# Optimization experiments

Hardware: AMD Instinct MI355X
Metric: run time of the kernel (lower is better)

## Reference

```python
"""One inference step (prompt group + sample group, shared weights) of a Hymba-style hybrid decoder.

Each layer (pre-RMSNorm, plain residual adds):
  h += 0.5 * SwiGLU_1(rmsnorm(h))                       (macaron half-step FFN)
  u  = rmsnorm(h) @ w_in                                (one combined input projection, columns partitioned
                                                        among the HGRN2 head group and the Mamba-2 head group)
  HGRN2 group (4 heads, key/value dim 128): f = lb + (1-lb) sigmoid(u_f), k = 1 - f, v = u_i, q = silu(u_q),
        S_t = diag(f_t) S_{t-1} + k_t v_t^T, o_t = S_t^T q_t (chunkwise), per-head RMSNorm * silu(u_g)
  Mamba-2 group (8 heads of dim 64, 2 B/C groups, state 128): causal depthwise conv(4) + SiLU on x/B/C,
        SSD chunked scan h_t = exp(dt_t A) h_{t-1} + dt_t x_t B_t^T, y_t = h_t C_t + D x_t,
        grouped RMSNorm(y * silu(z))
  h += concat(hgrn_out, ssm_out) @ w_out                (one output projection)
  h += 0.5 * SwiGLU_2(rmsnorm(h))                       (macaron half-step FFN)
Final RMSNorm. 16 learned meta tokens are prepended to prompt sequences and dropped from y_prompt.

Inputs:
  x_prompt   (BATCH, SEQ, D_MODEL)
  x_sample   (DEC_BATCH, DEC_SEQ, D_MODEL)
  state_hgrn (DEPTH, DEC_BATCH, HG_HEADS, HG_HEAD_DIM, HG_HEAD_DIM)   HGRN2 matrix state
  state_ssm  (DEPTH, DEC_BATCH, SSM_HEADS, SSM_HEAD_DIM, SSM_STATE)   Mamba-2 SSM state
  state_conv (DEPTH, DEC_BATCH, CONV_WIDTH-1, CONV_DIM)               last raw (pre-conv) x/B/C rows
Returns the tuple:
  (y_prompt    (BATCH, SEQ, D_MODEL),
   y_sample    (DEC_BATCH, DEC_SEQ, D_MODEL),
   hgrn_prompt (DEPTH, BATCH, HG_HEADS, HG_HEAD_DIM, HG_HEAD_DIM),
   ssm_prompt  (DEPTH, BATCH, SSM_HEADS, SSM_HEAD_DIM, SSM_STATE),
   conv_prompt (DEPTH, BATCH, CONV_WIDTH-1, CONV_DIM),
   hgrn_sample (DEPTH, DEC_BATCH, HG_HEADS, HG_HEAD_DIM, HG_HEAD_DIM),
   ssm_sample  (DEPTH, DEC_BATCH, SSM_HEADS, SSM_HEAD_DIM, SSM_STATE),
   conv_sample (DEPTH, DEC_BATCH, CONV_WIDTH-1, CONV_DIM))
"""
import math, functools
import jax, jax.numpy as jnp
from jax import lax


D_MODEL = 1024
BATCH = 8
SEQ = 2048
DEPTH = 1
DEC_BATCH = 128
DEC_SEQ = 1

N_META = 16
D_MIX = D_MODEL
HG_WIDTH = D_MIX // 2
HG_HEAD_DIM = 128
HG_HEADS = HG_WIDTH // HG_HEAD_DIM
HG_CHUNK = 64
SSM_WIDTH = D_MIX - HG_WIDTH
SSM_HEAD_DIM = 64
SSM_HEADS = SSM_WIDTH // SSM_HEAD_DIM
SSM_GROUPS = 2
SSM_STATE = 128
SSM_CHUNK = 128
CONV_WIDTH = 4
CONV_DIM = SSM_WIDTH + 2 * SSM_GROUPS * SSM_STATE
D_FF = 2816
D_IN_PROJ = 4 * HG_WIDTH + SSM_WIDTH + CONV_DIM + SSM_HEADS
SPLITS = (HG_WIDTH, 2 * HG_WIDTH, 3 * HG_WIDTH, 4 * HG_WIDTH,
          4 * HG_WIDTH + SSM_WIDTH, 4 * HG_WIDTH + SSM_WIDTH + CONV_DIM)
EPS = 1e-6


def rmsnorm(x, w):
    xf = x.astype(jnp.float32)
    y = xf * lax.rsqrt(jnp.mean(xf * xf, axis=-1, keepdims=True) + EPS)
    return (y * w.astype(jnp.float32)).astype(x.dtype)


def swiglu(x, wg, wu, wd):
    return (jax.nn.silu(x @ wg) * (x @ wu)) @ wd


def forget_lower_bound(lb_logits, layer):
    return jnp.cumsum(jax.nn.softmax(lb_logits.astype(jnp.float32), axis=0), axis=0)[layer]


def hgrn2_chunked(q, k, v, logf, s0, chunk):
    bsz, seqlen, nh, _ = q.shape
    dv = v.shape[-1]
    n = seqlen // chunk

    def to_chunks(t):
        return jnp.moveaxis(t.reshape((bsz, n, chunk) + t.shape[2:]), 1, 0)

    causal = jnp.tril(jnp.ones((chunk, chunk), dtype=bool))[None, :, :, None, None]

    def step(s, inp):
        qc, kc, vc, lc = inp
        b = jnp.cumsum(lc, axis=1)
        decay = jnp.exp(jnp.where(causal, b[:, :, None] - b[:, None, :], -jnp.inf))
        scores = jnp.einsum('bthk,bshk,btshk->bhts', qc, kc, decay)
        o = (jnp.einsum('bhts,bshv->bthv', scores, vc)
             + jnp.einsum('bthk,bhkv->bthv', qc * jnp.exp(b), s))
        b_last = b[:, -1]
        s = (s * jnp.exp(b_last)[..., None]
             + jnp.einsum('bshk,bshv->bhkv', kc * jnp.exp(b_last[:, None] - b), vc))
        return s, o

    s, o = lax.scan(step, s0, (to_chunks(q), to_chunks(k), to_chunks(v), to_chunks(logf)))
    return jnp.moveaxis(o, 0, 1).reshape(bsz, seqlen, nh, dv), s


def ssd_chunked(x, dt, bm, cm, h0, chunk, a_neg):
    bsz, seqlen, nh, hp = x.shape
    ng, ns = bm.shape[2], bm.shape[3]
    rep = nh // ng
    n = seqlen // chunk

    def to_chunks(t):
        return jnp.moveaxis(t.reshape((bsz, n, chunk) + t.shape[2:]), 1, 0)

    causal = jnp.tril(jnp.ones((chunk, chunk), dtype=bool))
    a_g = a_neg.reshape(ng, rep)

    def step(h, inp):
        xc, dtc, bc, cc = inp
        cum = jnp.cumsum(dtc * a_g, axis=1)
        cum_t = jnp.moveaxis(cum, 1, -1)
        seg = jnp.exp(jnp.where(causal, cum_t[..., :, None] - cum_t[..., None, :], -jnp.inf))
        cb = jnp.einsum('btgn,bsgn->bgts', cc, bc)
        y = jnp.einsum('bgts,bgrts,bsgr,bsgrp->btgrp', cb, seg, dtc, xc)
        y = y + jnp.einsum('btgn,bgrpn,btgr->btgrp', cc, h, jnp.exp(cum))
        last = cum[:, -1]
        h = (h * jnp.exp(last)[..., None, None]
             + jnp.einsum('bsgn,bsgr,bsgrp->bgrpn', bc, dtc * jnp.exp(last[:, None] - cum), xc))
        return h, y

    xg = x.reshape(bsz, seqlen, ng, rep, hp)
    dtg = dt.reshape(bsz, seqlen, ng, rep)
    h, y = lax.scan(step, h0.reshape(bsz, ng, rep, hp, ns),
                    (to_chunks(xg), to_chunks(dtg), to_chunks(bm), to_chunks(cm)))
    return jnp.moveaxis(y, 0, 1).reshape(bsz, seqlen, nh, hp), h.reshape(bsz, nh, hp, ns)


def run_segments(scan_fn, chunk, segs, state, *seqs):
    outs = []
    off = 0
    for n in segs:
        o, state = scan_fn(*[s[:, off:off + n] for s in seqs], state, math.gcd(n, chunk))
        outs.append(o)
        off += n
    return jnp.concatenate(outs, axis=1), state


def causal_conv(xbc, buf, w, b):
    xp = jnp.concatenate([buf, xbc], axis=1)
    seqlen = xbc.shape[1]
    out = b + xp[:, 0:seqlen] * w[0]
    for j in range(1, CONV_WIDTH):
        out = out + xp[:, j:j + seqlen] * w[j]
    return jax.nn.silu(out), xp[:, xp.shape[1] - (CONV_WIDTH - 1):]


def decoder_layer(h, segs, s_hg, s_ssm, s_conv, lb, n1, w1g, w1u, w1d, nm, w_in, hg_norm,
                  conv_w, conv_b, dt_bias, a_log, d_skip, ssm_norm, w_out, n2, w2g, w2u, w2d):
    f32 = jnp.float32
    bsz, seqlen, _ = h.shape
    h = h + 0.5 * swiglu(rmsnorm(h, n1), w1g, w1u, w1d)
    u = rmsnorm(h, nm) @ w_in
    q, fz, iv, g, z, xbc, dt_raw = jnp.split(u, SPLITS, axis=-1)

    fz = fz.astype(f32)
    logf = jnp.log(lb + (1.0 - lb) * jax.nn.sigmoid(fz))
    kk = (1.0 - lb) * jax.nn.sigmoid(-fz)
    hg_shape = (bsz, seqlen, HG_HEADS, HG_HEAD_DIM)
    o_hg, s_hg = run_segments(hgrn2_chunked, HG_CHUNK, segs, s_hg.astype(f32),
                              jax.nn.silu(q.astype(f32)).reshape(hg_shape), kk.reshape(hg_shape),
                              iv.astype(f32).reshape(hg_shape), logf.reshape(hg_shape))
    o_hg = o_hg * lax.rsqrt(jnp.mean(o_hg * o_hg, axis=-1, keepdims=True) + EPS)
    o_hg = o_hg.reshape(bsz, seqlen, HG_WIDTH) * hg_norm.astype(f32) * jax.nn.silu(g.astype(f32))

    xbc_act, conv_buf = causal_conv(xbc.astype(f32), s_conv.astype(f32), conv_w.astype(f32), conv_b.astype(f32))
    xs, bm, cm = jnp.split(xbc_act, (SSM_WIDTH, SSM_WIDTH + SSM_GROUPS * SSM_STATE), axis=-1)
    xs = xs.reshape(bsz, seqlen, SSM_HEADS, SSM_HEAD_DIM)
    bm = bm.reshape(bsz, seqlen, SSM_GROUPS, SSM_STATE)
    cm = cm.reshape(bsz, seqlen, SSM_GROUPS, SSM_STATE)
    dt = jax.nn.softplus(dt_raw.astype(f32) + dt_bias.astype(f32))
    a_neg = -jnp.exp(a_log.astype(f32))
    y, s_ssm = run_segments(functools.partial(ssd_chunked, a_neg=a_neg), SSM_CHUNK, segs,
                            s_ssm.astype(f32), xs, dt, bm, cm)
    y = y + d_skip.astype(f32)[:, None] * xs
    yz = (y.reshape(bsz, seqlen, SSM_WIDTH) * jax.nn.silu(z.astype(f32))).reshape(bsz, seqlen, SSM_GROUPS, -1)
    yz = yz * lax.rsqrt(jnp.mean(yz * yz, axis=-1, keepdims=True) + EPS)
    yz = yz.reshape(bsz, seqlen, SSM_WIDTH) * ssm_norm.astype(f32)

    mix = jnp.concatenate([o_hg, yz], axis=-1).astype(h.dtype) @ w_out
    h = h + mix
    h = h + 0.5 * swiglu(rmsnorm(h, n2), w2g, w2u, w2d)
    return h, s_hg, s_ssm, conv_buf


def setup_inputs(seed: int = 0) -> dict:
    key = jax.random.key(seed)
    ks = jax.random.split(key, 32)
    f32 = jnp.float32

    def nrm(k, shape, scale):
        return scale * jax.random.normal(k, shape, f32)

    L = DEPTH
    dt0 = jnp.exp(jax.random.uniform(ks[20], (L, SSM_HEADS), f32, math.log(1e-3), math.log(1e-1)))
    return {
        'x_prompt': nrm(ks[0], (BATCH, SEQ, D_MODEL), 1.0),
        'x_sample': nrm(ks[1], (DEC_BATCH, DEC_SEQ, D_MODEL), 1.0),
        'state_hgrn': nrm(ks[2], (L, DEC_BATCH, HG_HEADS, HG_HEAD_DIM, HG_HEAD_DIM), 0.3),
        'state_ssm': nrm(ks[3], (L, DEC_BATCH, SSM_HEADS, SSM_HEAD_DIM, SSM_STATE), 0.1),
        'state_conv': nrm(ks[4], (L, DEC_BATCH, CONV_WIDTH - 1, CONV_DIM), 1.0),
        'meta_tokens': nrm(ks[5], (N_META, D_MODEL), 1.0),
        'lb_logits': nrm(ks[6], (L + 1, HG_WIDTH), 0.5),
        'norm_ffn1': 1.0 + nrm(ks[7], (L, D_MODEL), 0.02),
        'w_ffn1_gate': nrm(ks[8], (L, D_MODEL, D_FF), D_MODEL ** -0.5),
        'w_ffn1_up': nrm(ks[9], (L, D_MODEL, D_FF), D_MODEL ** -0.5),
        'w_ffn1_down': nrm(ks[10], (L, D_FF, D_MODEL), D_FF ** -0.5),
        'norm_mix': 1.0 + nrm(ks[11], (L, D_MODEL), 0.02),
        'w_in': nrm(ks[12], (L, D_MODEL, D_IN_PROJ), D_MODEL ** -0.5),
        'hg_norm': 1.0 + nrm(ks[13], (L, HG_WIDTH), 0.02),
        'conv_w': nrm(ks[14], (L, CONV_WIDTH, CONV_DIM), CONV_WIDTH ** -0.5),
        'conv_b': nrm(ks[15], (L, CONV_DIM), 0.01),
        'dt_bias': dt0 + jnp.log(-jnp.expm1(-dt0)),
        'a_log': jnp.log(jax.random.uniform(ks[21], (L, SSM_HEADS), f32, 1.0, 16.0)),
        'd_skip': 1.0 + nrm(ks[16], (L, SSM_HEADS), 0.1),
        'ssm_norm': 1.0 + nrm(ks[17], (L, SSM_WIDTH), 0.02),
        'w_out': nrm(ks[18], (L, D_MIX, D_MODEL), D_MIX ** -0.5),
        'norm_ffn2': 1.0 + nrm(ks[19], (L, D_MODEL), 0.02),
        'w_ffn2_gate': nrm(ks[22], (L, D_MODEL, D_FF), D_MODEL ** -0.5),
        'w_ffn2_up': nrm(ks[23], (L, D_MODEL, D_FF), D_MODEL ** -0.5),
        'w_ffn2_down': nrm(ks[24], (L, D_FF, D_MODEL), D_FF ** -0.5),
        'norm_final': 1.0 + nrm(ks[25], (D_MODEL,), 0.02),
    }


def reference(x_prompt, x_sample, state_hgrn, state_ssm, state_conv, meta_tokens, lb_logits,
              norm_ffn1, w_ffn1_gate, w_ffn1_up, w_ffn1_down, norm_mix, w_in, hg_norm, conv_w, conv_b,
              dt_bias, a_log, d_skip, ssm_norm, w_out, norm_ffn2, w_ffn2_gate, w_ffn2_up, w_ffn2_down,
              norm_final):
    f32 = jnp.float32
    bp, seq_p, _ = x_prompt.shape
    seq_s = x_sample.shape[1]
    meta = jnp.broadcast_to(meta_tokens.astype(x_prompt.dtype)[None], (bp, N_META, D_MODEL))
    hp = jnp.concatenate([meta, x_prompt], axis=1)
    hs = x_sample
    hg_p, ssm_p, conv_p, hg_s, ssm_s, conv_s = [], [], [], [], [], []
    for l in range(DEPTH):
        lb = forget_lower_bound(lb_logits, l)
        w = (norm_ffn1[l], w_ffn1_gate[l], w_ffn1_up[l], w_ffn1_down[l], norm_mix[l], w_in[l], hg_norm[l],
             conv_w[l], conv_b[l], dt_bias[l], a_log[l], d_skip[l], ssm_norm[l], w_out[l],
             norm_ffn2[l], w_ffn2_gate[l], w_ffn2_up[l], w_ffn2_down[l])
        hp, a, b, c = decoder_layer(
            hp, (N_META, seq_p),
            jnp.zeros((bp, HG_HEADS, HG_HEAD_DIM, HG_HEAD_DIM), f32),
            jnp.zeros((bp, SSM_HEADS, SSM_HEAD_DIM, SSM_STATE), f32),
            jnp.zeros((bp, CONV_WIDTH - 1, CONV_DIM), f32),
            lb, *w)
        hg_p.append(a)
        ssm_p.append(b)
        conv_p.append(c)
        hs, a, b, c = decoder_layer(hs, (seq_s,), state_hgrn[l], state_ssm[l], state_conv[l], lb, *w)
        hg_s.append(a)
        ssm_s.append(b)
        conv_s.append(c)
    y_prompt = rmsnorm(hp[:, N_META:], norm_final)
    y_sample = rmsnorm(hs, norm_final)
    dt_out = x_prompt.dtype
    hgrn_prompt = jnp.stack(hg_p).astype(dt_out)
    ssm_prompt = jnp.stack(ssm_p).astype(dt_out)
    conv_prompt = jnp.stack(conv_p).astype(dt_out)
    hgrn_sample = jnp.stack(hg_s).astype(dt_out)
    ssm_sample = jnp.stack(ssm_s).astype(dt_out)
    conv_sample = jnp.stack(conv_s).astype(dt_out)
    return (y_prompt, y_sample, hgrn_prompt, ssm_prompt, conv_prompt, hgrn_sample, ssm_sample, conv_sample)
```

## Files before the change

kernel.hip:

```cpp
#include <hip/hip_runtime.h>
#include <cstdio>
#include <cstdint>
namespace pg8 {
#define PG8_LAS __attribute__((address_space(3)))
typedef unsigned short bf16_t;
typedef short bf16x8 __attribute__((ext_vector_type(8)));
typedef float f32x4 __attribute__((ext_vector_type(4)));
typedef unsigned u32x4 __attribute__((ext_vector_type(4)));
constexpr int BM = 256, BK = 64, HALF = 128, HTB = HALF * BK * 2  , STAGE_BYTES = 8 * HTB, NXCD = 8, WGM = 8;

__host__ __device__ __forceinline__ int lds_byte(int r, int c) { const int st = (r >> 4) * 2 + (c >> 5), rr = r & 15, cc = c & 31, ob = rr * 64 + cc * 2; return st * 1024 + (ob ^ (((ob >> 9) & 1) << 5)); }
__host__ __device__ __forceinline__ void stage_rc(int b, int& R, int& C) { const int st = b / 1024, sb = b % 1024, swz = sb ^ (((sb >> 9) & 1) << 5); R = (st >> 1) * 16 + swz / 64; C = (st & 1) * 32 + (swz % 64) / 2; }
__host__ __device__ __forceinline__ int perm32(int rho) { const int n = rho >> 4, i = rho & 15; return 8 * (i >> 2) + 4 * n + (i & 3); }

struct Unit { int pm, pn, k0, nt, kind, slot; };
struct Gemm { const bf16_t* A; const bf16_t* Bt; int M, N, K, lda; };

struct MixOrder {
    int nM, nN, nwg, G, c, ppu, npieces, rounds, wgm;
    __host__ __device__ __forceinline__ void init(int nM_, int N, int K, int G_, int c_, int split, int wgm_) { wgm = wgm_; nM = nM_; nN = N / BM; nwg = nM * nN; G = G_; c = c_; ppu = K / (2 * BK); npieces = split ? nN * ppu : 0; rounds = (nwg + G - 1) / G; }
    __host__ __device__ __forceinline__ bool next(int i, Unit& u) const {
        if (i >= rounds) { const int p = (i - rounds) * G + c; if (p >= npieces) return false; u.pm = nM; u.pn = p / ppu; u.k0 = 2 * (p % ppu); u.nt = 2; u.kind = 1; u.slot = p; return true; }
        const long L = (long)i * G + c; if (L >= nwg) return false;
        int wgid = (int)L; { const int q = nwg / NXCD, r = nwg % NXCD, xcd = wgid % NXCD, off = wgid / NXCD; wgid = (xcd < r ? xcd * (q + 1) : r * (q + 1) + (xcd - r) * q) + off; }
        const int nig = wgm * nN, gid = wgid / nig, fm = gid * wgm, gsz = (nM - fm) < wgm ? (nM - fm) : wgm;
        u.pm = fm + ((wgid % nig) % gsz); u.pn = (wgid % nig) / gsz; u.k0 = 0; u.nt = 2 * ppu; u.kind = 0; u.slot = 0; return true;
    }
};

__device__ __forceinline__ unsigned cvt_pk_bf16(float lo, float hi) { unsigned r; asm volatile("v_cvt_pk_bf16_f32 %0, %1, %2" : "=v"(r) : "v"(lo), "v"(hi)); return r; }
typedef float f32x2 __attribute__((ext_vector_type(2)));
constexpr float EPSN = 1e-6f;
__device__ __forceinline__ float row_rstd(const float* SS, int row) {
    const f32x4* p = (const f32x4*)(SS + (size_t)row * 16);
    const f32x4 a = p[0], b = p[1], c = p[2], d = p[3];
    const float s = (((a[0] + a[1]) + (a[2] + a[3])) + ((b[0] + b[1]) + (b[2] + b[3]))) + (((c[0] + c[1]) + (c[2] + c[3])) + ((d[0] + d[1]) + (d[2] + d[3])));
    return __builtin_amdgcn_rsqf(s * (1.0f / 1024.0f) + EPSN);
}
__device__ __forceinline__ float silu_f(float x) { return x * __builtin_amdgcn_rcpf(1.0f + __expf(-x)); }
typedef unsigned u32x2 __attribute__((ext_vector_type(2)));

struct EpiSwiglu {
    static constexpr bool PERM = true, AFTER_DRAIN = false;
    bf16_t* H; const float* RSTD; int ldh, nkt;
    __device__ __forceinline__ void operator()(const f32x4 (&acc)[2][2][4][2], const Unit& u, int wr, int wc, int fr, int fq) const {
        const int row0 = u.pm * BM + wr * 64 + fr, col0 = u.pn * 128 + wc * 32 + 8 * fq;
        float rs8[8];
#pragma unroll
        for (int i = 0; i < 8; ++i) rs8[i] = RSTD[row0 + (i >> 2) * HALF + (i & 3) * 16];
#pragma unroll
        for (int ai = 0; ai < 2; ++ai)
#pragma unroll
            for (int m = 0; m < 4; ++m) {
                const int row = row0 + ai * HALF + m * 16;
                const float rs = rs8[ai * 4 + m];
                float h[8];
#pragma unroll
                for (int n = 0; n < 2; ++n)
#pragma unroll
                    for (int j = 0; j < 4; ++j) { const float g = acc[ai][0][m][n][j] * rs, up = acc[ai][1][m][n][j] * rs; h[n * 4 + j] = silu_f(g) * up; }
                u32x4 w; w.x = cvt_pk_bf16(h[0], h[1]); w.y = cvt_pk_bf16(h[2], h[3]); w.z = cvt_pk_bf16(h[4], h[5]); w.w = cvt_pk_bf16(h[6], h[7]);
                if (ldh) *(u32x4*)(H + (size_t)row * ldh + col0) = w;
                else *(u32x4*)(H + ((size_t)((row >> 8) * nkt + (col0 >> 6)) * 256 + (row & 255)) * 64 + (col0 & 63)) = w;
            }
    }
};

struct EpiResid {
    static constexpr bool PERM = false, AFTER_DRAIN = false;
    const bf16_t* RB; float* D0;
    const float* RX; float* DX;
    bf16_t* HB; float* SS; float scale; unsigned long long* gran;
    __device__ __forceinline__ void operator()(const f32x4 (&acc)[2][2][4][2], const Unit& u, int wr, int wc, int fr, int fq) const {
        const int col0 = u.pn * BM + wc * 32 + 4 * fq;
        if (u.pm < 64) {
            const bf16_t* rb = RB + (size_t)u.pm * BM * 1024; float* db = D0 ? D0 + (size_t)u.pm * BM * 1024 : nullptr;
            u32x2 rn[2][2];
            { const size_t off0 = (size_t)(wr * 64 + fr) * 1024 + col0;
#pragma unroll
              for (int bj = 0; bj < 2; ++bj)
#pragma unroll
                  for (int n = 0; n < 2; ++n) rn[bj][n] = *(const u32x2*)(rb + off0 + bj * HALF + n * 16); }
#pragma unroll
            for (int ai = 0; ai < 2; ++ai)
#pragma unroll
                for (int m = 0; m < 4; ++m) {
                    int lrow = ai * HALF + wr * 64 + m * 16 + fr;
                    asm volatile("" : "+v"(lrow));
                    const size_t off = (size_t)lrow * 1024 + col0;
                    u32x2 rc[2][2];
#pragma unroll
                    for (int bj = 0; bj < 2; ++bj)
#pragma unroll
                        for (int n = 0; n < 2; ++n) rc[bj][n] = rn[bj][n];
                    if (ai * 4 + m < 7) { const int nx = ai * 4 + m + 1; int lnx = (nx >> 2) * HALF + wr * 64 + (nx & 3) * 16 + fr; asm volatile("" : "+v"(lnx));
                        const size_t offn = (size_t)lnx * 1024 + col0;
#pragma unroll
                        for (int bj = 0; bj < 2; ++bj)
#pragma unroll
                            for (int n = 0; n < 2; ++n) rn[bj][n] = *(const u32x2*)(rb + offn + bj * HALF + n * 16); }
                    float sq = 0.f;
#pragma unroll
                    for (int bj = 0; bj < 2; ++bj)
#pragma unroll
                        for (int n = 0; n < 2; ++n) {
                            const u32x2 rr = rc[bj][n];
                            const f32x4 r = (f32x4){__builtin_bit_cast(float, rr.x << 16), __builtin_bit_cast(float, rr.x & 0xffff0000u), __builtin_bit_cast(float, rr.y << 16), __builtin_bit_cast(float, rr.y & 0xffff0000u)};
                            const f32x4 o = r + acc[ai][bj][m][n] * scale;
                            if (db) *(f32x4*)(db + off + bj * HALF + n * 16) = o;
                            sq += (o[0] * o[0] + o[1] * o[1]) + (o[2] * o[2] + o[3] * o[3]);
                            if (HB) { u32x2 w; w.x = cvt_pk_bf16(o[0], o[1]); w.y = cvt_pk_bf16(o[2], o[3]); *(u32x2*)(HB + ((size_t)u.pm * BM + lrow) * 1024 + col0 + bj * HALF + n * 16) = w; }
                        }
                    sq += __shfl_xor(sq, 16); sq += __shfl_xor(sq, 32);
                    if (fq == 0) { if (gran) __hip_atomic_store(gran + ((size_t)u.pm * BM + lrow) * 16 + u.pn * 4 + wc, (1ull << 32) | (unsigned long long)__builtin_bit_cast(unsigned, sq), __ATOMIC_RELAXED, __HIP_MEMORY_SCOPE_AGENT);
                        else SS[((size_t)u.pm * BM + lrow) * 16 + u.pn * 4 + wc] = sq; }
                    asm volatile("" ::: "memory");
                }
        } else {
#pragma unroll
            for (int ai = 0; ai < 2; ++ai)
#pragma unroll
                for (int m = 0; m < 4; ++m) {
                    int lrow = ai * HALF + wr * 64 + m * 16 + fr;
                    asm volatile("" : "+v"(lrow));
                    const size_t off = (size_t)lrow * 1024 + col0;
                    float sq = 0.f;
#pragma unroll
                    for (int bj = 0; bj < 2; ++bj)
#pragma unroll
                        for (int n = 0; n < 2; ++n) {
                            const f32x4 o = *(const f32x4*)(RX + off + bj * HALF + n * 16) + acc[ai][bj][m][n] * scale;
                            *(f32x4*)(DX + off + bj * HALF + n * 16) = o;
                            sq += (o[0] * o[0] + o[1] * o[1]) + (o[2] * o[2] + o[3] * o[3]);
                            if (HB) { u32x2 w; w.x = cvt_pk_bf16(o[0], o[1]); w.y = cvt_pk_bf16(o[2], o[3]); *(u32x2*)(HB + ((size_t)u.pm * BM + lrow) * 1024 + col0 + bj * HALF + n * 16) = w; }
                        }
                    sq += __shfl_xor(sq, 16); sq += __shfl_xor(sq, 32);
                    if (fq == 0) SS[((size_t)u.pm * BM + lrow) * 16 + u.pn * 4 + wc] = sq;
                    asm volatile("" ::: "memory");
                }
        }
    }
};

struct EpiInproj {
    static constexpr bool PERM = true, AFTER_DRAIN = false;
    const float* RSTD; bf16_t* QZ; float* FZ; bf16_t* VB; bf16_t* GB; bf16_t* XBC; float* DT;
    const float* hgn; const float* dtb; float* convp; float* convs;
    __device__ __forceinline__ void operator()(const f32x4 (&acc)[2][2][4][2], const Unit& u, int wr, int wc, int fr, int fq) const {
        const int type = u.pn;
        const int row0 = u.pm * BM + wr * 64 + fr;
        float rs8[8];
#pragma unroll
        for (int i = 0; i < 8; ++i) rs8[i] = RSTD[row0 + (i >> 2) * HALF + (i & 3) * 16];
#pragma unroll
        for (int ai = 0; ai < 2; ++ai)
#pragma unroll
            for (int m = 0; m < 4; ++m) {
                const int row = row0 + ai * HALF + m * 16;
                const float rs = rs8[ai * 4 + m];
#pragma unroll
                for (int bj = 0; bj < 2; ++bj) {
                    const int c0 = 128 * bj + 32 * wc + 8 * fq;
                    float v[8];
#pragma unroll
                    for (int n = 0; n < 2; ++n)
#pragma unroll
                        for (int j = 0; j < 4; ++j) v[n * 4 + j] = acc[ai][bj][m][n][j] * rs;
                    if (type < 2 || (type >= 8 && type < 10)) {
                        const int col = (type < 2 ? 256 * type : 512 + 256 * (type - 8)) + c0;
#pragma unroll
                        for (int j = 0; j < 8; ++j) v[j] = silu_f(v[j]);
                        u32x4 w; w.x = cvt_pk_bf16(v[0], v[1]); w.y = cvt_pk_bf16(v[2], v[3]); w.z = cvt_pk_bf16(v[4], v[5]); w.w = cvt_pk_bf16(v[6], v[7]);
                        *(u32x4*)(QZ + (size_t)row * 1024 + col) = w;
                    } else if (type < 4) {
                        const int col = 256 * (type - 2) + c0;
                        *(f32x4*)(FZ + (size_t)row * 512 + col) = (f32x4){v[0], v[1], v[2], v[3]};
                        *(f32x4*)(FZ + (size_t)row * 512 + col + 4) = (f32x4){v[4], v[5], v[6], v[7]};
                    } else if (type < 6) {
                        const int col = 256 * (type - 4) + c0;
                        u32x4 w; w.x = cvt_pk_bf16(v[0], v[1]); w.y = cvt_pk_bf16(v[2], v[3]); w.z = cvt_pk_bf16(v[4], v[5]); w.w = cvt_pk_bf16(v[6], v[7]);
                        *(u32x4*)(VB + (size_t)row * 512 + col) = w;
                    } else if (type < 8) {
                        const int col = 256 * (type - 6) + c0;
                        const f32x4 n0 = *(const f32x4*)(hgn + col), n1 = *(const f32x4*)(hgn + col + 4);
#pragma unroll
                        for (int j = 0; j < 4; ++j) { v[j] = silu_f(v[j]) * n0[j]; v[4 + j] = silu_f(v[4 + j]) * n1[j]; }
                        u32x4 w; w.x = cvt_pk_bf16(v[0], v[1]); w.y = cvt_pk_bf16(v[2], v[3]); w.z = cvt_pk_bf16(v[4], v[5]); w.w = cvt_pk_bf16(v[6], v[7]);
                        *(u32x4*)(GB + (size_t)row * 512 + col) = w;
                    } else if (type < 14) {
                        const int col = 256 * (type - 10) + c0;
                        u32x4 w; w.x = cvt_pk_bf16(v[0], v[1]); w.y = cvt_pk_bf16(v[2], v[3]); w.z = cvt_pk_bf16(v[4], v[5]); w.w = cvt_pk_bf16(v[6], v[7]);
                        *(u32x4*)(XBC + (size_t)row * 1024 + col) = w;
                        float* cs = nullptr;
                        if (row < 16384) { const int t = row & 2047; if (t >= 2045) cs = convp + ((size_t)(row >> 11) * 3 + (t - 2045)) * 1024 + col; }
                        else if (row >= 16400 && row < 16528) cs = convs + ((size_t)(row - 16400) * 3 + 2) * 1024 + col;
                        if (cs) { *(f32x4*)cs = (f32x4){v[0], v[1], v[2], v[3]}; *(f32x4*)(cs + 4) = (f32x4){v[4], v[5], v[6], v[7]}; }
                    } else {
                        if (bj == 0 && wc == 0 && fq == 0) {
                            float d[8];
#pragma unroll
                            for (int j = 0; j < 8; ++j) { const float x = v[j] + dtb[j]; d[j] = x > 20.f ? x : log1pf(__expf(x)); }
                            *(f32x4*)(DT + (size_t)row * 8) = (f32x4){d[0], d[1], d[2], d[3]};
                            *(f32x4*)(DT + (size_t)row * 8 + 4) = (f32x4){d[4], d[5], d[6], d[7]};
                        }
                    }
                }
            }
    }
};
template <class Epi, class Sched, bool ALIGN_EPI = false, bool SP2 = false>
__device__ __forceinline__ void gemm_phase(PG8_LAS unsigned char* lds, const Gemm g, const Sched& S, const Epi& E, float* slab) {
    int tid_ = threadIdx.x; asm volatile("" : "+v"(tid_));
    const int tid = tid_, wid = __builtin_amdgcn_readfirstlane(tid >> 6), lane = tid & 63, wr = wid >> 2, wc = wid & 3, fr = lane & 15, fq = lane >> 4;
    const int K = g.K;
    unsigned voffA[2], voffB[2]; int aoff, boff;
#define PG8_LANE_OFFSETS(T_) do { _Pragma("unroll") for (int i = 0; i < 2; ++i) { int R, C; stage_rc((T_) * 16 + i * 8192, R, C); const int Rb = Epi::PERM ? ((R & ~31) + perm32(R & 31)) : R; \
        voffA[i] = (unsigned)(R * (g.lda ? g.lda : BK) + C) * 2u; voffB[i] = (unsigned)(Rb * K + C) * 2u; } \
        aoff = lds_byte((((T_) >> 8) & 1) * 64 + ((T_) & 15), (((T_) >> 4) & 3) * 8); boff = lds_byte((((T_) >> 6) & 3) * 32 + ((T_) & 15), (((T_) >> 4) & 3) * 8); } while (0)
    PG8_LANE_OFFSETS(tid);
    const size_t kstep = (size_t)(BK * 2), kstepA = g.lda ? (size_t)(BK * 2) : (size_t)(BM * BK * 2);
    const size_t hstep = (size_t)HALF * K * 2, hstepA = g.lda ? (size_t)HALF * g.lda * 2 : (size_t)(HALF * BK * 2);
    const size_t tstep = 2 * hstep, tstepA = g.lda ? 2 * hstepA : (size_t)(K / BK) * (BM * BK * 2);
    const unsigned ldsw = (unsigned)wid * 1024u;
#define PG8_SA(b, h) (((b) * 2 + (h)) * HTB)
#define PG8_SB(b, h) ((4 + (b) * 2 + (h)) * HTB)
#define PG8_STAGE(bufoff, gbase, voff) do { _Pragma("unroll") for (int _i = 0; _i < 2; ++_i) \
        __builtin_amdgcn_global_load_lds((const unsigned*)((const char*)(gbase) + (voff)[_i]), (PG8_LAS unsigned*)(lds + (bufoff) + ldsw + _i * 8192), 16, 0, 0); } while (0)
#define PG8_LDA(dst, b, h) do { _Pragma("unroll") for (int m = 0; m < 4; ++m) _Pragma("unroll") for (int k = 0; k < 2; ++k) dst[m][k] = *(const PG8_LAS bf16x8*)(lds + PG8_SA(b, h) + aoff + m * 2048 + k * 1024); } while (0)
#define PG8_LDB(dst, b, h) do { _Pragma("unroll") for (int n = 0; n < 2; ++n) _Pragma("unroll") for (int k = 0; k < 2; ++k) dst[n][k] = *(const PG8_LAS bf16x8*)(lds + PG8_SB(b, h) + boff + n * 2048 + k * 1024); } while (0)
#define PG8_MMA(ai, bj, At, Bt) do { __builtin_amdgcn_s_setprio(1); _Pragma("unroll") for (int m = 0; m < 4; ++m) _Pragma("unroll") for (int n = 0; n < 2; ++n) _Pragma("unroll") for (int k = 0; k < 2; ++k) \
        acc[ai][bj][m][n] = __builtin_amdgcn_mfma_f32_16x16x32_bf16(Bt[n][k], At[m][k], acc[ai][bj][m][n], 0, 0, 0); __builtin_amdgcn_s_setprio(0); } while (0)
#define PG8_WAIT_V(n) asm volatile("s_waitcnt vmcnt(" #n ")" ::: "memory")
#define PG8_WAIT_L(n) asm volatile("s_waitcnt lgkmcnt(" #n ")" ::: "memory")
#define PG8_BAR __builtin_amdgcn_s_barrier()
#define PG8_SCHED __builtin_amdgcn_sched_barrier(0)
    Unit cur, nxt; int ui = 0;
    if (!S.next(0, cur)) return;
    f32x4 acc[2][2][4][2];
#pragma unroll
    for (int a = 0; a < 2; ++a)
#pragma unroll
        for (int b = 0; b < 2; ++b)
#pragma unroll
            for (int m = 0; m < 4; ++m)
#pragma unroll
                for (int n = 0; n < 2; ++n) acc[a][b][m][n] = (f32x4){0.f, 0.f, 0.f, 0.f};
    bf16x8 At[4][2], B0[2][2], B1[2][2];
    const char* cA = (const char*)g.A + (size_t)cur.pm * tstepA + (size_t)cur.k0 * kstepA; const char* cB = (const char*)g.Bt + (size_t)cur.pn * tstep + (size_t)cur.k0 * kstep;
    if constexpr (SP2) {
        PG8_STAGE(PG8_SB(0, 0), cB, voffB); PG8_STAGE(PG8_SB(0, 1), cB + hstep, voffB); PG8_STAGE(PG8_SA(0, 0), cA, voffA); PG8_STAGE(PG8_SA(0, 1), cA + hstepA, voffA);
        if (wr == 1) PG8_BAR;
        PG8_WAIT_V(2); PG8_BAR;
        PG8_STAGE(PG8_SB(1, 0), cB + kstep, voffB); PG8_STAGE(PG8_SA(1, 0), cA + kstepA, voffA); PG8_STAGE(PG8_SB(1, 1), cB + hstep + kstep, voffB);
        PG8_WAIT_V(6); PG8_BAR;
    } else {
        PG8_STAGE(PG8_SB(0, 0), cB, voffB); PG8_STAGE(PG8_SA(0, 0), cA, voffA); PG8_STAGE(PG8_SB(0, 1), cB + hstep, voffB); PG8_STAGE(PG8_SA(0, 1), cA + hstepA, voffA);
        if (wr == 1) PG8_BAR;
        PG8_WAIT_V(4); PG8_BAR;
        PG8_STAGE(PG8_SB(1, 0), cB + kstep, voffB); PG8_STAGE(PG8_SA(1, 0), cA + kstepA, voffA); PG8_STAGE(PG8_SB(1, 1), cB + hstep + kstep, voffB);
        PG8_WAIT_V(6); PG8_BAR;
    }
    for (;;) {
        const bool has_next = S.next(ui + 1, nxt);
        const char* nA = has_next ? (const char*)g.A + (size_t)nxt.pm * tstepA + (size_t)nxt.k0 * kstepA : cA; const char* nB = has_next ? (const char*)g.Bt + (size_t)nxt.pn * tstep + (size_t)nxt.k0 * kstep : cB;
        const int nt = cur.nt;
        for (int t = 0; t < nt; t += 2) {
            const bool last = (t == nt - 2);
            const char* a1 = cA + (size_t)(t + 1) * kstepA;
            const char* a2 = last ? nA : cA + (size_t)(t + 2) * kstepA; const char* b2 = last ? nB : cB + (size_t)(t + 2) * kstep;
            const char* a3 = a2 + kstepA; const char* b3 = b2 + kstep;
            if constexpr (SP2) {
            PG8_LDB(B0, 0, 0); PG8_LDB(B1, 0, 1); PG8_SCHED; PG8_LDA(At, 0, 0); PG8_STAGE(PG8_SA(1, 1), a1 + hstepA, voffA);
            PG8_WAIT_V(8); PG8_WAIT_L(0); PG8_BAR; PG8_MMA(0, 0, At, B0); PG8_MMA(0, 1, At, B1); PG8_BAR; PG8_SCHED;
            PG8_LDA(At, 0, 1); PG8_STAGE(PG8_SB(0, 0), b2, voffB); PG8_STAGE(PG8_SB(0, 1), b2 + hstep, voffB); PG8_STAGE(PG8_SA(0, 0), a2, voffA);
            PG8_WAIT_V(8); PG8_WAIT_L(0); PG8_BAR; PG8_MMA(1, 0, At, B0); PG8_MMA(1, 1, At, B1); PG8_BAR; PG8_SCHED;
            PG8_LDB(B0, 1, 0); PG8_LDB(B1, 1, 1); PG8_SCHED; PG8_LDA(At, 1, 0); PG8_STAGE(PG8_SA(0, 1), a2 + hstepA, voffA);
            PG8_WAIT_V(8); PG8_WAIT_L(0); PG8_BAR; PG8_MMA(0, 0, At, B0); PG8_MMA(0, 1, At, B1); PG8_BAR; PG8_SCHED;
            PG8_LDA(At, 1, 1); PG8_STAGE(PG8_SB(1, 0), b3, voffB); PG8_STAGE(PG8_SB(1, 1), b3 + hstep, voffB); PG8_STAGE(PG8_SA(1, 0), a3, voffA);
            PG8_WAIT_V(8); PG8_WAIT_L(0); PG8_BAR; PG8_MMA(1, 0, At, B0); PG8_MMA(1, 1, At, B1); PG8_BAR; PG8_SCHED;
            } else {
            PG8_LDB(B0, 0, 0); PG8_SCHED; PG8_LDA(At, 0, 0); PG8_STAGE(PG8_SA(1, 1), a1 + hstepA, voffA);
            PG8_WAIT_L(8); PG8_BAR; PG8_WAIT_L(0); PG8_MMA(0, 0, At, B0); PG8_BAR; PG8_SCHED;
            PG8_LDB(B1, 0, 1); PG8_STAGE(PG8_SB(0, 0), b2, voffB);
            PG8_BAR; PG8_WAIT_L(0); PG8_MMA(0, 1, At, B1); PG8_BAR;
            PG8_LDA(At, 0, 1); PG8_STAGE(PG8_SA(0, 0), a2, voffA);
            PG8_BAR; PG8_WAIT_L(0); PG8_MMA(1, 0, At, B0); PG8_BAR; PG8_SCHED;
            PG8_STAGE(PG8_SB(0, 1), b2 + hstep, voffB);
            PG8_WAIT_V(6); PG8_BAR; PG8_MMA(1, 1, At, B1); PG8_BAR;
            PG8_LDB(B0, 1, 0); PG8_SCHED; PG8_LDA(At, 1, 0); PG8_STAGE(PG8_SA(0, 1), a2 + hstepA, voffA);
            PG8_WAIT_L(8); PG8_BAR; PG8_WAIT_L(0); PG8_MMA(0, 0, At, B0); PG8_BAR; PG8_SCHED;
            PG8_LDB(B1, 1, 1); PG8_STAGE(PG8_SB(1, 0), b3, voffB);
            PG8_BAR; PG8_WAIT_L(0); PG8_MMA(0, 1, At, B1); PG8_BAR;
            PG8_LDA(At, 1, 1); PG8_STAGE(PG8_SA(1, 0), a3, voffA);
            PG8_BAR; PG8_WAIT_L(0); PG8_MMA(1, 0, At, B0); PG8_BAR; PG8_SCHED;
            PG8_STAGE(PG8_SB(1, 1), b3 + hstep, voffB);
            PG8_WAIT_V(6); PG8_BAR; PG8_MMA(1, 1, At, B1); PG8_BAR;
            }
        }
        if constexpr (ALIGN_EPI) { if (wr == 0) PG8_BAR; }
        if (cur.kind == 1) {
            float* sb = slab + (size_t)cur.slot * 65536;
#pragma unroll
            for (int a = 0; a < 2; ++a)
#pragma unroll
                for (int m = 0; m < 4; ++m) {
                    int lrow = a * HALF + wr * 64 + m * 16 + fr; asm volatile("" : "+v"(lrow));
                    float* rp = sb + (size_t)lrow * 256 + wc * 32 + 4 * fq;
#pragma unroll
                    for (int b = 0; b < 2; ++b)
#pragma unroll
                        for (int n = 0; n < 2; ++n) *(f32x4*)(rp + b * HALF + n * 16) = acc[a][b][m][n];
                }
        } else {
            E(acc, cur, wr, wc, fr, fq);
        }
        if (!has_next) break;
#pragma unroll
        for (int a = 0; a < 2; ++a)
#pragma unroll
            for (int b = 0; b < 2; ++b)
#pragma unroll
                for (int m = 0; m < 4; ++m)
#pragma unroll
                    for (int n = 0; n < 2; ++n) acc[a][b][m][n] = (f32x4){0.f, 0.f, 0.f, 0.f};
        cur = nxt; cA = nA; cB = nB; ++ui;
        if constexpr (ALIGN_EPI) { if (wr == 1) PG8_BAR; }
    }
    PG8_WAIT_V(0);
    if constexpr (!ALIGN_EPI) { if (wr == 0) PG8_BAR; }
    PG8_BAR;
#undef PG8_LANE_OFFSETS
#undef PG8_SA
#undef PG8_SB
#undef PG8_STAGE
#undef PG8_LDA
#undef PG8_LDB
#undef PG8_MMA
#undef PG8_WAIT_V
#undef PG8_WAIT_L
#undef PG8_BAR
#undef PG8_SCHED
}
}
constexpr int NWAVES = 8;
constexpr int D = 1024, NBATCH = 8, SEQ = 2048, NMETA = 16, NSMP = 128, FF = 2816;
constexpr int MP = NBATCH * SEQ;
constexpr int ROW_META = MP, ROW_SMP = MP + NMETA;
constexpr int M = 16640;
constexpr int NIN = 3592, NINP = 3840;
constexpr int LDH = 0;
constexpr int CH = 64, NCH = SEQ / CH;
constexpr float EPS = 1e-6f;
constexpr size_t O_YP = 0, O_YS = O_YP + (size_t)MP * D, O_HGP = O_YS + (size_t)NSMP * D, O_SSP = O_HGP + (size_t)NBATCH * 4 * 128 * 128, O_CVP = O_SSP + (size_t)NBATCH * 8 * 64 * 128,
                 O_HGS = O_CVP + (size_t)NBATCH * 3 * 1024, O_SSS = O_HGS + (size_t)NSMP * 4 * 128 * 128, O_CVS = O_SSS + (size_t)NSMP * 8 * 64 * 128, O_END = O_CVS + (size_t)NSMP * 3 * 1024;
constexpr size_t KiB = 1024, MiB = 1u << 20;
constexpr size_t WS_CTL = 0, CTL_ZERO_BYTES = 1 * MiB;
constexpr size_t WS_WGU1 = 1 * MiB, WS_WD1 = 12 * MiB, WS_WIN = 17 * MiB + 512 * KiB, WS_WOUT = 25 * MiB, WS_WGU2 = 27 * MiB, WS_WD2 = 38 * MiB;
constexpr size_t WS_HB = 44 * MiB;
constexpr size_t WS_R = 77 * MiB;
constexpr size_t WS_H = WS_R;
constexpr size_t WS_QZ = 77 * MiB;
constexpr size_t WS_FZ = 110 * MiB;
constexpr size_t WS_VB = 143 * MiB;
constexpr size_t WS_GB = 160 * MiB;
constexpr size_t WS_XBC = 177 * MiB;
constexpr size_t WS_UM = 210 * MiB;
constexpr size_t WS_DT = 243 * MiB;
constexpr size_t WS_ER = 244 * MiB, WS_EL = 245 * MiB;
constexpr size_t WS_DCY = 246 * MiB;
constexpr size_t WS_LB = 246 * MiB + 512 * KiB;
constexpr size_t WS_HX0 = 247 * MiB, WS_HX = 248 * MiB;
constexpr size_t WS_SS1 = 249 * MiB, WS_SS2 = 250 * MiB + 256 * KiB, WS_SS3 = 251 * MiB + 512 * KiB, WS_SS4 = 252 * MiB + 768 * KiB;
constexpr size_t WS_END = 256 * MiB;
constexpr size_t UTH_ENT = 128 * 128;
constexpr size_t UM_ENT = 64 * 128;
static_assert(WS_HB + (size_t)M * 1024 * 2 <= WS_R && (1024 + 4) * UTH_ENT * 2 <= (size_t)MP * D * 4, "hb / UTH (in the y_prompt output region)");
static_assert(WS_H + (size_t)M * FF * 2 <= WS_XBC && WS_QZ + (size_t)M * 2048 <= WS_FZ && WS_FZ + (size_t)M * 2048 <= WS_VB && WS_VB + (size_t)M * 1024 <= WS_GB && WS_GB + (size_t)M * 1024 <= WS_XBC, "map 1");
static_assert(WS_XBC + (size_t)M * 2048 <= WS_UM && WS_UM + (2048 + 8) * UM_ENT * 2 <= WS_DT && WS_DT + (size_t)M * 32 <= WS_ER && WS_SS4 + (size_t)M * 64 <= WS_END, "map 2");
constexpr int CW_BAR = 4096;
constexpr int RING_BYTES = 131072, LDSCTL_OFF = RING_BYTES, MISC_OFF = LDSCTL_OFF + 320, LDS_BYTES = 147456;

#define GAS __attribute__((address_space(1)))
#define LAS __attribute__((address_space(3)))
typedef unsigned short bf16;
typedef unsigned v4u __attribute__((ext_vector_type(4)));
typedef float f32x4 __attribute__((ext_vector_type(4)));
typedef float f32x16 __attribute__((ext_vector_type(16)));
typedef short bf16x8 __attribute__((ext_vector_type(8)));
typedef GAS unsigned gu32;
#define RLX_AGENT __ATOMIC_RELAXED, __HIP_MEMORY_SCOPE_AGENT
#define LDS_WAIT() asm volatile("s_waitcnt lgkmcnt(0)" ::: "memory")
#define VM_WAIT() asm volatile("s_waitcnt vmcnt(0)" ::: "memory")
typedef __bf16 bf16x2_t __attribute__((ext_vector_type(2)));
__device__ __forceinline__ unsigned pk2(float lo, float hi) { bf16x2_t v; v.x = (__bf16)lo; v.y = (__bf16)hi; return __builtin_bit_cast(unsigned, v); }
__device__ __forceinline__ unsigned f2bf(float f) { return (unsigned)__builtin_bit_cast(unsigned short, (__bf16)f); }
__device__ __forceinline__ float bf2f(unsigned short b) { return __builtin_bit_cast(float, (unsigned)b << 16); }
__device__ __forceinline__ float sigm(float x) { return __builtin_amdgcn_rcpf(1.0f + __expf(-x)); }
__device__ __forceinline__ float silu(float x) { return x * __builtin_amdgcn_rcpf(1.0f + __expf(-x)); }
#define XB_TMO      128
#define XB_XCNT(j)  (256  + 64 * (j))
#define XB_XSUB(j)  (1280 + 64 * (j))
#define XB_XGEN(j)  (2304 + 64 * (j))
#define XB_TOP      3328
#define XB_TOPGEN   3392
#define XCD_BAR_WORDS 3456
#define XB_SPIN_CAP (1u << 18)

__device__ __forceinline__ unsigned xb_ld(unsigned* p)              { return __hip_atomic_load(p, __ATOMIC_RELAXED, __HIP_MEMORY_SCOPE_AGENT); }
__device__ __forceinline__ unsigned xb_add(unsigned* p, unsigned v) { return __hip_atomic_fetch_add(p, v, __ATOMIC_RELAXED, __HIP_MEMORY_SCOPE_AGENT); }
__device__ __forceinline__ unsigned xb_xcc_id() { return (unsigned)__builtin_amdgcn_s_getreg((3 << 11) | 20) & 0xFu; }
#define XB_SPIN(cond, bar) do { unsigned _sp = 0; while (cond) { __builtin_amdgcn_s_sleep(1); \
    if ((++_sp & 255u) == 0u) { if (xb_ld(&(bar)[XB_TMO])) break; if (_sp > XB_SPIN_CAP) { atomicAdd(&(bar)[XB_TMO], 1u); break; } } } } while (0)

struct XcdBarrier {
    unsigned* bar; unsigned x;
    volatile LAS unsigned* st;
};

__device__ __forceinline__ XcdBarrier xcd_barrier_post(unsigned* bar, volatile LAS unsigned* st) {
    XcdBarrier b; b.bar = bar; b.x = xb_xcc_id(); b.st = st;
    if (threadIdx.x == 0) (void)xb_add(&bar[XB_XCNT(b.x)], 1u);
    return b;
}
__device__ __forceinline__ void xcd_barrier_complete(unsigned* bar, unsigned x, unsigned& nloc, unsigned& nx) {
    const unsigned G = gridDim.x * gridDim.y * gridDim.z;
    unsigned sum, cnt, mine, sp = 0u;
    for (;;) {
        sum = 0u; cnt = 0u; mine = 0u;
#pragma unroll
        for (unsigned j = 0; j < 16; ++j) { const unsigned c = xb_ld(&bar[XB_XCNT(j)]); sum += c; cnt += (c > 0u) ? 1u : 0u; mine = (j == x) ? c : mine; }
        if (sum == G) break;
        __builtin_amdgcn_s_sleep(1);
        if ((++sp & 255u) == 0u) { if (xb_ld(&bar[XB_TMO])) break; if (sp > XB_SPIN_CAP) { atomicAdd(&bar[XB_TMO], 1u); break; } }
    }
    nloc = mine > 0u ? mine : 1u; nx = cnt > 0u ? cnt : 1u;
}

__device__ __forceinline__ void xcd_barrier(const XcdBarrier& b) {
    asm volatile("s_waitcnt vmcnt(0)" ::: "memory");
    __syncthreads();
    if (threadIdx.x == 0) {
        unsigned* bar = b.bar;
        __builtin_amdgcn_s_waitcnt(0);
        unsigned nloc = b.st[0], nx = b.st[1];
        if (nloc == 0u) { xcd_barrier_complete(bar, b.x, nloc, nx); b.st[0] = nloc; b.st[1] = nx; }
        const unsigned old = xb_add(&bar[XB_XSUB(b.x)], 1u);
        const unsigned gen = old / nloc;
        if (old + 1u == (gen + 1u) * nloc) {
            __builtin_amdgcn_fence(__ATOMIC_RELEASE, "agent");
            asm volatile("s_waitcnt vmcnt(0)" ::: "memory");
            const unsigned og = xb_add(&bar[XB_TOP], 1u);
            const unsigned tg = og / nx;
            if (og + 1u == (tg + 1u) * nx) xb_add(&bar[XB_TOPGEN], 1u);
            else XB_SPIN(xb_ld(&bar[XB_TOPGEN]) == tg, bar);
            xb_add(&bar[XB_XGEN(b.x)], 1u);
            __builtin_amdgcn_fence(__ATOMIC_ACQUIRE, "agent");
            asm volatile("s_waitcnt vmcnt(0)" ::: "memory");
        } else {
            XB_SPIN(xb_ld(&bar[XB_XGEN(b.x)]) == gen, bar);
            __builtin_amdgcn_fence(__ATOMIC_ACQUIRE, "agent");
            asm volatile("s_waitcnt vmcnt(0)" ::: "memory");
        }
    }
    __syncthreads();
}
struct Frame {
    LAS unsigned char* lds;
    volatile LAS unsigned* MISC;
    gu32* ctl;
    int tid, lane, wave, vcu, G;
    GAS float* out; GAS unsigned char* ws;
};
#define WSP(T, off) ((T*)(F.ws + (off)))
#define OUTP(off) ((float*)(F.out + (off)))
#define UTHP ((bf16*)OUTP(O_YP))
constexpr int TAB_OFF = MISC_OFF + 256;
__device__ __forceinline__ const float* inp(const Frame& F, int k) {
    const unsigned long long v = ((const LAS unsigned long long*)(F.lds + TAB_OFF))[k];
    const unsigned lo = __builtin_amdgcn_readfirstlane((unsigned)v), hi = __builtin_amdgcn_readfirstlane((unsigned)(v >> 32));
    return (const float*)(const GAS float*)(((unsigned long long)hi << 32) | lo);
}
__device__ __forceinline__ float wave_sum(float v) {
#pragma unroll
    for (int o = 1; o < 64; o <<= 1) v += __shfl_xor(v, o);
    return v;
}
__device__ __forceinline__ float half_sum32(float v) {
#pragma unroll
    for (int o = 1; o < 32; o <<= 1) v += __shfl_xor(v, o);
    return v;
}
__device__ __forceinline__ float rowsum16(const float (&v)[16], int lane, int& rsel) {
    const bool b4 = (lane & 16) != 0, b3 = (lane & 8) != 0, b2 = (lane & 4) != 0, b1 = (lane & 2) != 0;
    float a[8], b[4], c2[2];
#pragma unroll
    for (int j = 0; j < 8; ++j) { const float t = __shfl_xor(b4 ? v[j] : v[j + 8], 16); a[j] = (b4 ? v[j + 8] : v[j]) + t; }
#pragma unroll
    for (int j = 0; j < 4; ++j) { const float t = __shfl_xor(b3 ? a[j] : a[j + 4], 8); b[j] = (b3 ? a[j + 4] : a[j]) + t; }
#pragma unroll
    for (int j = 0; j < 2; ++j) { const float t = __shfl_xor(b2 ? b[j] : b[j + 2], 4); c2[j] = (b2 ? b[j + 2] : b[j]) + t; }
    float d = (b1 ? c2[1] : c2[0]) + __shfl_xor(b1 ? c2[0] : c2[1], 2);
    d += __shfl_xor(d, 1);
    rsel = (b4 ? 8 : 0) + (b3 ? 4 : 0) + (b2 ? 2 : 0) + (b1 ? 1 : 0);
    return d;
}
__device__ __forceinline__ void tr_item(const float* W, int N, int K, int k0, int n0, const float* nw, bf16* dst, LAS float* scr, int lane) {
    float v[32];
    const int n = n0 + (lane & 31);
#pragma unroll
    for (int i = 0; i < 32; ++i) { const int kk = 2 * i + (lane >> 5); v[i] = (n < N) ? W[(size_t)(k0 + kk) * N + n] : 0.f; }
    if (nw) {
#pragma unroll
        for (int i = 0; i < 32; ++i) v[i] *= nw[k0 + 2 * i + (lane >> 5)];
    }
#pragma unroll
    for (int i = 0; i < 32; ++i) scr[(2 * i + (lane >> 5)) * 33 + (lane & 31)] = v[i];
    LDS_WAIT(); asm volatile("" ::: "memory");
    const int c = lane & 7;
#pragma unroll
    for (int j = 0; j < 4; ++j) { const int nn = (lane >> 3) + 8 * j; const LAS float* s = scr + (8 * c) * 33 + nn;
        v4u o; o.x = pk2(s[0 * 33], s[1 * 33]); o.y = pk2(s[2 * 33], s[3 * 33]); o.z = pk2(s[4 * 33], s[5 * 33]); o.w = pk2(s[6 * 33], s[7 * 33]);
        *(GAS v4u*)(dst + (size_t)nn * K + k0 + 8 * c) = o; }
    LDS_WAIT(); asm volatile("" ::: "memory");
}
constexpr int P0_I_GU = 16 * 88, P0_I_IN = 16 * 120, P0_I_OUT = 16 * 32, P0_NITEMS = 6 * P0_I_GU + P0_I_IN + P0_I_OUT, P0_ITEMS_FIRST = 2 * P0_I_GU;
__device__ __forceinline__ void p0_weight_items(Frame& F, int lo, int hi, int iw, int nw_) {
    LAS float* scr = (LAS float*)(F.lds + F.wave * 16384);
    const int lane = F.lane;
    constexpr int I_GU = P0_I_GU, I_DN = 44 * 32, I_IN = P0_I_IN;
    static_assert(I_DN == I_GU, "items");
    for (int it = lo + iw; it < hi; it += nw_) {
        int r = it;
        if (r < 6 * I_GU) {
            const int which = r / I_GU; r -= which * I_GU;
            const int ffn = which / 3, kind = which % 3;
            if (kind < 2) {
                const int kb = r / 88, nb = r % 88, n0 = 32 * nb, k0 = 64 * kb;
                const float* W = ffn ? (kind ? inp(F, 23) : inp(F, 22)) : (kind ? inp(F, 9) : inp(F, 8)); const float* nw = ffn ? inp(F, 21) : inp(F, 7);
                bf16* base = WSP(bf16, ffn ? WS_WGU2 : WS_WGU1);
                const int drow = 256 * (n0 >> 7) + (n0 & 127) + 128 * kind;
                tr_item(W, FF, 1024, k0, n0, nw, base + (size_t)drow * 1024, scr, lane);
            } else {
                const int kb = r / 32, nb = r % 32, n0 = 32 * nb, k0 = 64 * kb;
                const float* W = ffn ? inp(F, 24) : inp(F, 10);
                bf16* base = WSP(bf16, ffn ? WS_WD2 : WS_WD1);
                tr_item(W, 1024, FF, k0, n0, nullptr, base + (size_t)n0 * FF, scr, lane);
            }
            continue;
        }
        r -= 6 * I_GU;
        if (r < I_IN) { const int kb = r / 120, nb = r % 120, n0 = 32 * nb, k0 = 64 * kb;
            tr_item(inp(F, 12), NIN, 1024, k0, n0, inp(F, 11), WSP(bf16, WS_WIN) + (size_t)n0 * 1024, scr, lane); continue; }
        r -= I_IN;
        { const int kb = r / 32, nb = r % 32, n0 = 32 * nb, k0 = 64 * kb;
          tr_item(inp(F, 20), 1024, 1024, k0, n0, nullptr, WSP(bf16, WS_WOUT) + (size_t)n0 * 1024, scr, lane); }
    }
}
__device__ __forceinline__ void p0_prologue(Frame& F, int defer) {
    const int gw = F.vcu * NWAVES + F.wave, NGW = F.G * NWAVES, lane = F.lane;
    p0_weight_items(F, 0, defer ? P0_ITEMS_FIRST : P0_NITEMS, gw, NGW);
    bf16* HB = WSP(bf16, WS_HB); float* RS1 = WSP(float, WS_SS1); float* HX0 = WSP(float, WS_HX0);
    {
        const float* x0 = inp(F, 0); const float* xm = inp(F, 5); const float* xs = inp(F, 1);
#define ROWSRC(m) ((m) < MP ? x0 + (size_t)(m) * D : (m) < ROW_SMP ? xm + (size_t)((m) - ROW_META) * D : (m) < ROW_SMP + NSMP ? xs + (size_t)((m) - ROW_SMP) * D : nullptr)
        f32x4 nx[4];
        { const float* src = gw < M ? ROWSRC(gw) : nullptr;
#pragma unroll
          for (int j = 0; j < 4; ++j) nx[j] = src ? ((const GAS f32x4*)src)[lane + 64 * j] : (f32x4){0.f, 0.f, 0.f, 0.f}; }
        for (int m = gw; m < M; m += NGW) {
            f32x4 v[4]; float s = 0.f;
#pragma unroll
            for (int j = 0; j < 4; ++j) v[j] = nx[j];
            { const int mn = m + NGW; const float* src = mn < M ? ROWSRC(mn) : nullptr;
#pragma unroll
              for (int j = 0; j < 4; ++j) nx[j] = src ? ((const GAS f32x4*)src)[lane + 64 * j] : (f32x4){0.f, 0.f, 0.f, 0.f}; }
#pragma unroll
            for (int j = 0; j < 4; ++j) s += (v[j][0] * v[j][0] + v[j][1] * v[j][1]) + (v[j][2] * v[j][2] + v[j][3] * v[j][3]);
            s = wave_sum(s);
            GAS unsigned long long* o8 = (GAS unsigned long long*)(HB + (size_t)m * D) + lane;
#pragma unroll
            for (int j = 0; j < 4; ++j) o8[64 * j] = (unsigned long long)pk2(v[j][0], v[j][1]) | ((unsigned long long)pk2(v[j][2], v[j][3]) << 32);
            if (lane == 0) RS1[m] = 1.0f / sqrtf(s * (1.0f / 1024.0f) + EPS);
            if (m >= MP) {
#pragma unroll
                for (int j = 0; j < 4; ++j) ((GAS f32x4*)(HX0 + (size_t)(m - MP) * D))[lane + 64 * j] = v[j];
            }
        }
#undef ROWSRC
    }
    if (gw == 0) { float* LB = WSP(float, WS_LB); const float* l = inp(F, 6);
        for (int c = lane; c < 512; c += 64) LB[c] = 1.0f / (1.0f + __expf(l[512 + c] - l[c])); }
}
template <int ppu> __device__ __forceinline__ void fix_extra(Frame& F, int split, const float* slab, const float* RX, float* DX, bf16* HB, const float* SS, float* RSTD, float scale) {
    const int lane = F.lane;
    if (split) {
        LAS float* red = (LAS float*)F.lds;
        for (int lr = F.vcu; lr < 256; lr += F.G) {
            if (F.wave < 4) {
                const int j = F.wave;
                const float* sp = slab + (size_t)j * ppu * 65536 + (size_t)lr * 256 + 4 * lane; f32x4 sum = (f32x4){0.f, 0.f, 0.f, 0.f};
#pragma unroll
                for (int p = 0; p < ppu; ++p) sum = sum + *(const GAS f32x4*)(sp + (size_t)p * 65536);
                const f32x4 v = ((const GAS f32x4*)(RX + (size_t)lr * 1024))[lane + 64 * j] + sum * scale;
                const float ss = wave_sum((v[0] * v[0] + v[1] * v[1]) + (v[2] * v[2] + v[3] * v[3]));
                ((GAS f32x4*)(DX + (size_t)lr * 1024))[lane + 64 * j] = v;
                ((GAS unsigned long long*)(HB + (size_t)(MP + lr) * 1024))[lane + 64 * j] = (unsigned long long)pk2(v[0], v[1]) | ((unsigned long long)pk2(v[2], v[3]) << 32);
                if (lane == 0) red[j] = ss;
            }
            __syncthreads();
            if (F.tid == 0) RSTD[MP + lr] = 1.0f / sqrtf(((red[0] + red[1]) + (red[2] + red[3])) * (1.0f / 1024.0f) + EPS);
            __syncthreads();
        }
    }
    const int gt = F.vcu * (NWAVES * 64) + F.tid, NT = F.G * NWAVES * 64, nrows = split ? MP : M;
    for (int r = gt; r < nrows; r += NT) RSTD[r] = pg8::row_rstd(SS, r);
}
template <int ppu> __device__ __forceinline__ void p8_final(Frame& F, int split, const float* slab) {
    const int gw = F.vcu * NWAVES + F.wave, NGW = F.G * NWAVES, lane = F.lane;
    const float* SS4 = WSP(float, WS_SS4); const float* nf = inp(F, 25);
    f32x4 w[4];
#pragma unroll
    for (int j = 0; j < 4; ++j) w[j] = ((const GAS f32x4*)nf)[lane + 64 * j];
    for (int m = split ? MP + gw : gw; m < MP + NSMP; m += NGW) {
        if (m < MP) {
            float* p = OUTP(O_YP) + (size_t)m * D;
            const float rs = pg8::row_rstd(SS4, m);
#pragma unroll
            for (int j = 0; j < 4; ++j) { f32x4 v = ((const GAS f32x4*)p)[lane + 64 * j]; v = v * rs * w[j]; ((GAS f32x4*)p)[lane + 64 * j] = v; }
        } else {
            const int s = m - MP, lr = NMETA + s; const float* src = WSP(float, WS_HX) + (size_t)lr * D; float* dst = OUTP(O_YS) + (size_t)s * D;
            f32x4 v[4]; float ss = 0.f;
#pragma unroll
            for (int j = 0; j < 4; ++j) { v[j] = ((const GAS f32x4*)src)[lane + 64 * j];
                if (split) { const float* sp = slab + (size_t)j * ppu * 65536 + (size_t)lr * 256 + 4 * lane; f32x4 sum = (f32x4){0.f, 0.f, 0.f, 0.f};
#pragma unroll
                    for (int p = 0; p < ppu; ++p) sum = sum + *(const GAS f32x4*)(sp + (size_t)p * 65536);
                    v[j] = v[j] + sum * 0.5f; }
                ss += (v[j][0] * v[j][0] + v[j][1] * v[j][1]) + (v[j][2] * v[j][2] + v[j][3] * v[j][3]); }
            const float rs = split ? 1.0f / sqrtf(wave_sum(ss) * (1.0f / 1024.0f) + EPS) : pg8::row_rstd(SS4, ROW_SMP + s);
#pragma unroll
            for (int j = 0; j < 4; ++j) ((GAS f32x4*)dst)[lane + 64 * j] = v[j] * rs * w[j];
        }
    }
}
__device__ __forceinline__ int rowreg(int reg, int lane) { return (reg & 3) + 8 * (reg >> 2) + 4 * (lane >> 5); }
template <int K> __device__ __forceinline__ void mma32_ll(f32x16& acc, const LAS bf16* A, int lda, const LAS bf16* B, int ldb, int lane) {
    const LAS bf16* pa = A + (lane & 31) * lda + 8 * (lane >> 5); const LAS bf16* pb = B + (lane & 31) * ldb + 8 * (lane >> 5);
#pragma unroll
    for (int k0 = 0; k0 < K; k0 += 16) { const bf16x8 a = *(const LAS bf16x8*)(pa + k0); const bf16x8 b = *(const LAS bf16x8*)(pb + k0); acc = __builtin_amdgcn_mfma_f32_32x32x16_bf16(a, b, acc, 0, 0, 0); }
}
template <int K> __device__ __forceinline__ void mma32_lg(f32x16& acc, const LAS bf16* A, int lda, const bf16* Bg, int ldb, int lane) {
    const LAS bf16* pa = A + (lane & 31) * lda + 8 * (lane >> 5); const bf16* pb = Bg + (size_t)(lane & 31) * ldb + 8 * (lane >> 5);
#pragma unroll
    for (int kc = 0; kc < K; kc += 64) {
        bf16x8 b[4];
#pragma unroll
        for (int k = 0; k < 4; ++k) b[k] = *(const GAS bf16x8*)(pb + kc + 16 * k);
#pragma unroll
        for (int k = 0; k < 4; ++k) { const bf16x8 a = *(const LAS bf16x8*)(pa + kc + 16 * k); acc = __builtin_amdgcn_mfma_f32_32x32x16_bf16(a, b[k], acc, 0, 0, 0); }
        asm volatile("" ::: "memory");
    }
}
__device__ __forceinline__ void load_frags8(const bf16* Bg, int ldb, int lane, bf16x8 (&b)[8]) {
    const bf16* pb = Bg + (size_t)(lane & 31) * ldb + 8 * (lane >> 5);
#pragma unroll
    for (int k = 0; k < 8; ++k) b[k] = *(const GAS bf16x8*)(pb + 16 * k);
}
__device__ __forceinline__ void mma32_lf8(f32x16& acc, const LAS bf16* A, int lda, const bf16x8 (&b)[8], int lane) {
    const LAS bf16* pa = A + (lane & 31) * lda + 8 * (lane >> 5);
#pragma unroll
    for (int k = 0; k < 8; ++k) { const bf16x8 a = *(const LAS bf16x8*)(pa + 16 * k); acc = __builtin_amdgcn_mfma_f32_32x32x16_bf16(a, b[k], acc, 0, 0, 0); }
}
#define ZERO16 ((f32x16){0.f,0.f,0.f,0.f,0.f,0.f,0.f,0.f,0.f,0.f,0.f,0.f,0.f,0.f,0.f,0.f})

struct HgP { int rowbase, h, nvalid, ent, eidx; };
__device__ __forceinline__ HgP hg_params(int i) {
    HgP p;
    if (i < 1024) { const int b = i >> 7, h = (i >> 5) & 3, c = i & 31; p.rowbase = b * SEQ + c * CH; p.h = h; p.nvalid = CH; p.ent = (b * 4 + h) * 32 + c; p.eidx = b * 32 + c; }
    else { const int h = i - 1024; p.rowbase = ROW_META; p.h = h; p.nvalid = NMETA; p.ent = 1024 + h; p.eidx = 256; }
    return p;
}
struct HgRaw { f32x4 fz[4]; v4u vb[2]; v4u qz[2]; v4u gb[2]; };
template <int PASS> __device__ __forceinline__ void hg_load(Frame& F, const HgP& p, HgRaw& r) {
    const int tid = F.tid;
    const float* FZ = WSP(float, WS_FZ) + (size_t)p.rowbase * 512 + 128 * p.h;
#pragma unroll
    for (int i = 0; i < 4; ++i) { const int idx = tid + 512 * i; r.fz[i] = *(const GAS f32x4*)(FZ + (size_t)(idx >> 5) * 512 + (idx & 31) * 4); }
    const bf16* VB = WSP(bf16, WS_VB) + (size_t)p.rowbase * 512 + 128 * p.h;
#pragma unroll
    for (int i = 0; i < 2; ++i) { const int idx = tid + 512 * i; r.vb[i] = *(const GAS v4u*)(VB + (size_t)(idx >> 4) * 512 + (idx & 15) * 8); }
    if (PASS == 3) { const bf16* QZ = WSP(bf16, WS_QZ) + (size_t)p.rowbase * 1024 + 128 * p.h;
#pragma unroll
        for (int i = 0; i < 2; ++i) { const int idx = tid + 512 * i; r.qz[i] = *(const GAS v4u*)(QZ + (size_t)(idx >> 4) * 1024 + (idx & 15) * 8); }
        const bf16* GB = WSP(bf16, WS_GB) + (size_t)p.rowbase * 512 + 128 * p.h;
#pragma unroll
        for (int i = 0; i < 2; ++i) { const int idx = tid + 512 * i; r.gb[i] = *(const GAS v4u*)(GB + (size_t)(idx >> 4) * 512 + (idx & 15) * 8); } }
}
template <int PASS> __device__ __forceinline__ void hgrn_item(Frame& F, const HgP p, HgRaw& raw, bool has_next, const HgP pn) {
    LAS unsigned char* L = F.lds;
    LAS float* TOT = (LAS float*)L;
    LAS float* FZL = (LAS float*)(L + 2048);
    LAS bf16* VL = (LAS bf16*)(L + 35840);
    LAS bf16* QN = (LAS bf16*)(L + 53248);
    LAS bf16* KN = (LAS bf16*)(L + 70656);
    LAS bf16* VT = (LAS bf16*)(L + 88064);
    LAS bf16* KT = (LAS bf16*)(L + 106496);
    LAS bf16* PP = (LAS bf16*)(L + 106496);
    LAS float* PART = (LAS float*)(L + 124928);
    LAS float* RS = (LAS float*)(L + 125952);
    const int tid = F.tid, lane = F.lane, w = F.wave, c = tid & 127, rg = tid >> 7;
    const int rowbase = p.rowbase, h = p.h;
#pragma unroll
    for (int i = 0; i < 4; ++i) { const int idx = tid + 512 * i; *(LAS f32x4*)(FZL + (idx >> 5) * 132 + (idx & 31) * 4) = raw.fz[i]; }
#pragma unroll
    for (int i = 0; i < 2; ++i) { const int idx = tid + 512 * i; *(LAS v4u*)(VL + (idx >> 4) * 136 + (idx & 15) * 8) = raw.vb[i]; if (PASS == 3) *(LAS v4u*)(QN + (idx >> 4) * 136 + (idx & 15) * 8) = raw.qz[i]; }
    v4u gbr[2]; if (PASS == 3) { gbr[0] = raw.gb[0]; gbr[1] = raw.gb[1]; }
    if (has_next) hg_load<PASS>(F, pn, raw);
    const float lbc = WSP(float, WS_LB)[128 * h + c];
    __syncthreads();
    float bl[16], kk[16], run = 0.f;
#pragma unroll
    for (int i = 0; i < 16; ++i) {
        const int t = rg * 16 + i; const float fz = FZL[t * 132 + c];
        const float sg = sigm(fz), f = lbc + (1.0f - lbc) * sg; float lf = __logf(f), k = (1.0f - lbc) * (1.0f - sg);
        if (t >= p.nvalid) { lf = 0.f; k = 0.f; }
        run += lf; bl[i] = run; kk[i] = k;
    }
    TOT[rg * 128 + c] = run;
    __syncthreads();
    const float t0 = TOT[c], t1 = TOT[128 + c], t2 = TOT[256 + c], t3 = TOT[384 + c];
    const float pre = rg == 0 ? 0.f : rg == 1 ? t0 : rg == 2 ? t0 + t1 : (t0 + t1) + t2;
    const float r = t0 + t1, blast = (t0 + t1) + (t2 + t3);
    unsigned pvv[8];
#pragma unroll
    for (int i = 0; i < 16; i += 2) pvv[i >> 1] = (unsigned)VL[(rg * 16 + i) * 136 + c] | ((unsigned)VL[(rg * 16 + i + 1) * 136 + c] << 16);
    *(LAS v4u*)(VT + c * 72 + rg * 16) = (v4u){pvv[0], pvv[1], pvv[2], pvv[3]}; *(LAS v4u*)(VT + c * 72 + rg * 16 + 8) = (v4u){pvv[4], pvv[5], pvv[6], pvv[7]};
    if (PASS == 1) {
        unsigned pkk[8];
#pragma unroll
        for (int i = 0; i < 16; i += 2) pkk[i >> 1] = pk2(kk[i] * __expf(r - (pre + bl[i])), kk[i + 1] * __expf(r - (pre + bl[i + 1])));
        *(LAS v4u*)(KT + c * 72 + rg * 16) = (v4u){pkk[0], pkk[1], pkk[2], pkk[3]}; *(LAS v4u*)(KT + c * 72 + rg * 16 + 8) = (v4u){pkk[4], pkk[5], pkk[6], pkk[7]};
        if (rg == 0) { WSP(float, WS_ER)[(size_t)p.eidx * 512 + 128 * h + c] = __expf(r); WSP(float, WS_EL)[(size_t)p.eidx * 512 + 128 * h + c] = __expf(blast - r); }
        __syncthreads();
        bf16* UT = UTHP + (size_t)p.ent * UTH_ENT;
        LAS bf16* OUT = (LAS bf16*)(L + 2048);
        const int vt = w >> 1;
#pragma unroll
        for (int q = 0; q < 2; ++q) {
            const int kt = (w & 1) * 2 + q;
            f32x16 acc = ZERO16;
            mma32_ll<64>(acc, VT + vt * 32 * 72, 72, KT + kt * 32 * 72, 72, lane);
#pragma unroll
            for (int reg = 0; reg < 16; ++reg) OUT[(vt * 32 + rowreg(reg, lane)) * 136 + kt * 32 + (lane & 31)] = (bf16)f2bf(acc[reg]);
        }
        __syncthreads();
#pragma unroll
        for (int i = 0; i < 4; ++i) { const int idx = tid + 512 * i, row = idx >> 4, pc = idx & 15; *(GAS v4u*)(UT + (size_t)row * 128 + pc * 8) = *(const LAS v4u*)(OUT + row * 136 + pc * 8); }
        __syncthreads();
    } else {
#pragma unroll
        for (int i = 0; i < 2; ++i) { const int idx = tid + 512 * i; *(LAS v4u*)((LAS bf16*)(L + 2048) + (idx >> 4) * 136 + (idx & 15) * 8) = gbr[i]; }
#pragma unroll
        for (int i = 0; i < 16; ++i) {
            const int t = rg * 16 + i; const float b = pre + bl[i];
            QN[t * 136 + c] = (bf16)f2bf(bf2f(QN[t * 136 + c]) * __expf(b - r));
            KN[t * 136 + c] = (bf16)f2bf(kk[i] * __expf(r - b));
        }
        __syncthreads();
        bf16x8 sfr[8];
        load_frags8(UTHP + (size_t)p.ent * UTH_ENT + (size_t)(w & 3) * 32 * 128, 128, lane, sfr);
        if (w < 4) {
            const int tm = w >> 1, sn = w & 1;
            f32x16 acc = ZERO16;
            if (!(tm == 0 && sn == 1)) mma32_ll<128>(acc, QN + tm * 32 * 136, 136, KN + sn * 32 * 136, 136, lane);
#pragma unroll
            for (int reg = 0; reg < 16; ++reg) { const int t = tm * 32 + rowreg(reg, lane), s = sn * 32 + (lane & 31);
                PP[t * 72 + s] = (s <= t) ? (bf16)f2bf(acc[reg]) : (bf16)0; }
        }
        __syncthreads();
        const int tm = w >> 2, vn = w & 3;
        f32x16 acc = ZERO16;
        mma32_ll<64>(acc, PP + tm * 32 * 72, 72, VT + vn * 32 * 72, 72, lane);
        mma32_lf8(acc, QN + tm * 32 * 136, 136, sfr, lane);
        { float sqv[16]; int rsel;
#pragma unroll
          for (int reg = 0; reg < 16; ++reg) sqv[reg] = acc[reg] * acc[reg];
          const float sq = rowsum16(sqv, lane, rsel); if ((lane & 1) == 0) PART[(tm * 32 + rowreg(rsel, lane)) * 4 + vn] = sq; }
        __syncthreads();
        if (tid < 64) RS[tid] = 1.0f / sqrtf(((PART[tid * 4] + PART[tid * 4 + 1]) + (PART[tid * 4 + 2] + PART[tid * 4 + 3])) * (1.0f / 128.0f) + EPS);
        __syncthreads();
        bf16* QZ = WSP(bf16, WS_QZ);
        LAS bf16* OUT = (LAS bf16*)(L + 2048);
#pragma unroll
        for (int reg = 0; reg < 16; ++reg) { const int t = tm * 32 + rowreg(reg, lane), v = vn * 32 + (lane & 31);
            OUT[t * 136 + v] = (bf16)f2bf(acc[reg] * RS[t] * bf2f(OUT[t * 136 + v])); }
        __syncthreads();
#pragma unroll
        for (int i = 0; i < 2; ++i) { const int idx = tid + 512 * i, row = idx >> 4, pc = idx & 15; *(GAS v4u*)(QZ + (size_t)(rowbase + row) * 1024 + 128 * h + pc * 8) = *(const LAS v4u*)(OUT + row * 136 + pc * 8); }
        __syncthreads();
    }
}

struct MbP { int rowbase, g, nvalid, ent0, estride; const bf16* prev; };
__device__ __forceinline__ bool mb_valid(int o, bool with_meta) { return o < 512 || (with_meta && o >= 516 && o < 518); }
__device__ __forceinline__ MbP mb_params(Frame& F, int j) {
    MbP p; const bf16* XBC = WSP(bf16, WS_XBC);
    if (j < 512) { const int b = j >> 6, g = (j >> 5) & 1, c = j & 31, rb = b * SEQ + c * CH; p.rowbase = rb; p.g = g; p.nvalid = CH; p.ent0 = (b * 8 + 4 * g) * 32 + c; p.estride = 32;
        p.prev = c > 0 ? XBC + (size_t)(rb - 3) * 1024 : XBC + (size_t)(ROW_META + 13) * 1024; }
    else { const int g = j - 516; p.rowbase = ROW_META; p.g = g; p.nvalid = NMETA; p.ent0 = 2048 + 4 * g; p.estride = 1; p.prev = nullptr; }
    return p;
}
struct MbRaw { v4u rx[4]; v4u halo; float dt; };
__device__ __forceinline__ int mb_bccol(int g, int pc) { return pc < 16 ? 512 + 128 * g + pc * 8 : 768 + 128 * g + (pc - 16) * 8; }
template <int PASS> __device__ __forceinline__ void mb_load(Frame& F, const MbP& p, MbRaw& r) {
    const int tid = F.tid; const bf16* X = WSP(bf16, WS_XBC) + (size_t)p.rowbase * 1024;
#pragma unroll
    for (int i = 0; i < 4; ++i) { const int idx = tid + 512 * i, row = idx >> 5, pc = idx & 31;
        r.rx[i] = *(const GAS v4u*)(X + (size_t)row * 1024 + 256 * p.g + pc * 8); }
    r.halo = (v4u){0u, 0u, 0u, 0u};
    if (p.prev && tid < 192) { const int hr = tid >> 6, pc = tid & 63; r.halo = *(const GAS v4u*)(p.prev + (size_t)hr * 1024 + (pc < 32 ? 256 * p.g + pc * 8 : mb_bccol(p.g, pc - 32))); }
    r.dt = 0.f;
    if (tid < 256) { const int t = tid & 63; if (t < p.nvalid) r.dt = WSP(float, WS_DT)[(size_t)(p.rowbase + t) * 8 + 4 * p.g + (tid >> 6)]; }
}
template <int PASS> __device__ __forceinline__ void mamba_item(Frame& F, const MbP p, MbRaw& raw, bool has_next, const MbP pn) {
    LAS unsigned char* L = F.lds;
    LAS float* CUM = (LAS float*)L;
    LAS float* DTV = (LAS float*)(L + 1024);
    LAS bf16* XT = (LAS bf16*)(L + 2048);
    LAS bf16* BT = (LAS bf16*)(L + 38912);
    LAS bf16* BN = (LAS bf16*)(L + 38912);
    LAS bf16* CN = (LAS bf16*)(L + 56320);
    LAS bf16* RAW = (LAS bf16*)(L + 73728);
    const int tid = F.tid, lane = F.lane, w = F.wave, g = p.g, rowbase = p.rowbase;
    if (w < 4) {
        const int head = 4 * g + w;
        const float dt = raw.dt;
        const float A = -__expf(inp(F, 17)[head]);
        float cum = dt * A;
#pragma unroll
        for (int o = 1; o < 64; o <<= 1) { const float n = __shfl_up(cum, o); if (lane >= o) cum += n; }
        const float last = __builtin_bit_cast(float, __builtin_amdgcn_readlane(__builtin_bit_cast(int, cum), 63));
        if (PASS == 1) { CUM[w * 64 + lane] = dt * __expf(last - cum); if (lane == 0) WSP(float, WS_DCY)[p.ent0 + w * p.estride] = __expf(last); }
        else { CUM[w * 64 + lane] = cum; DTV[w * 64 + lane] = dt; }
    }
#pragma unroll
    for (int i = 0; i < 4; ++i) { const int idx = tid + 512 * i; *(LAS v4u*)(RAW + ((idx >> 5) + 3) * 256 + (idx & 31) * 8) = raw.rx[i]; }
    if (tid < 192 && (tid & 63) < 32) *(LAS v4u*)(RAW + (tid >> 6) * 256 + (tid & 63) * 8) = raw.halo;
    __syncthreads();
    v4u rbc[4];
    {   const bf16* X = WSP(bf16, WS_XBC) + (size_t)rowbase * 1024;
#pragma unroll
        for (int i = 0; i < 4; ++i) { const int idx = tid + 512 * i, row = idx >> 5, pc = idx & 31;
            rbc[i] = (PASS == 3 || pc < 16) ? *(const GAS v4u*)(X + (size_t)row * 1024 + mb_bccol(g, pc)) : (v4u){0u, 0u, 0u, 0u}; } }
    const int ch = tid & 255, half = tid >> 8;
    const float* cw = inp(F, 14); const float* cbp = inp(F, 15);
    {
        const int col = 256 * g + ch;
        const float w0 = cw[col], w1 = cw[1024 + col], w2 = cw[2048 + col], w3 = cw[3072 + col], cb = cbp[col];
        float r0 = bf2f(RAW[(half * 32 + 0) * 256 + ch]), r1 = bf2f(RAW[(half * 32 + 1) * 256 + ch]), r2 = bf2f(RAW[(half * 32 + 2) * 256 + ch]);
        unsigned pk[16];
#pragma unroll
        for (int i = 0; i < 32; i += 2) {
            const int t = half * 32 + i;
            const float r3 = bf2f(RAW[(t + 3) * 256 + ch]), r4 = bf2f(RAW[(t + 4) * 256 + ch]);
            float a0 = silu(cb + w0 * r0 + w1 * r1 + w2 * r2 + w3 * r3), a1 = silu(cb + w0 * r1 + w1 * r2 + w2 * r3 + w3 * r4);
            if (PASS == 1) { a0 *= CUM[(ch >> 6) * 64 + t]; a1 *= CUM[(ch >> 6) * 64 + t + 1]; }
            pk[i >> 1] = pk2(a0, a1); r0 = r2; r1 = r3; r2 = r4;
        }
        LAS v4u* d = (LAS v4u*)(XT + ch * 72 + half * 32);
        d[0] = (v4u){pk[0], pk[1], pk[2], pk[3]}; d[1] = (v4u){pk[4], pk[5], pk[6], pk[7]}; d[2] = (v4u){pk[8], pk[9], pk[10], pk[11]}; d[3] = (v4u){pk[12], pk[13], pk[14], pk[15]};
    }
    __syncthreads();
#pragma unroll
    for (int i = 0; i < 4; ++i) { const int idx = tid + 512 * i; *(LAS v4u*)(RAW + ((idx >> 5) + 3) * 256 + (idx & 31) * 8) = rbc[i]; }
    if (tid < 192 && (tid & 63) >= 32) *(LAS v4u*)(RAW + (tid >> 6) * 256 + ((tid & 63) - 32) * 8) = raw.halo;
    if (has_next) mb_load<PASS>(F, pn, raw);
    __syncthreads();
    if (PASS == 3 || ch < 128) {
        const int col = ch < 128 ? 512 + 128 * g + ch : 768 + 128 * g + (ch - 128);
        const float w0 = cw[col], w1 = cw[1024 + col], w2 = cw[2048 + col], w3 = cw[3072 + col], cb = cbp[col];
        float r0 = bf2f(RAW[(half * 32 + 0) * 256 + ch]), r1 = bf2f(RAW[(half * 32 + 1) * 256 + ch]), r2 = bf2f(RAW[(half * 32 + 2) * 256 + ch]);
        unsigned pk[16];
#pragma unroll
        for (int i = 0; i < 32; i += 2) {
            const int t = half * 32 + i;
            const float r3 = bf2f(RAW[(t + 3) * 256 + ch]), r4 = bf2f(RAW[(t + 4) * 256 + ch]);
            const float a0 = silu(cb + w0 * r0 + w1 * r1 + w2 * r2 + w3 * r3), a1 = silu(cb + w0 * r1 + w1 * r2 + w2 * r3 + w3 * r4);
            if (PASS == 1) pk[i >> 1] = pk2(a0, a1);
            else { LAS bf16* dst = ch < 128 ? BN + ch : CN + (ch - 128); dst[t * 136] = (bf16)f2bf(a0); dst[(t + 1) * 136] = (bf16)f2bf(a1); }
            r0 = r2; r1 = r3; r2 = r4;
        }
        if (PASS == 1) { LAS v4u* d = (LAS v4u*)(BT + ch * 72 + half * 32);
            d[0] = (v4u){pk[0], pk[1], pk[2], pk[3]}; d[1] = (v4u){pk[4], pk[5], pk[6], pk[7]}; d[2] = (v4u){pk[8], pk[9], pk[10], pk[11]}; d[3] = (v4u){pk[12], pk[13], pk[14], pk[15]}; }
    }
    __syncthreads();
    bf16* UM = WSP(bf16, WS_UM);
    if (PASS == 1) {
        LAS bf16* OUT = (LAS bf16*)(L + 73728);
#pragma unroll
        for (int r = 0; r < 2; ++r) {
            const int hl = w >> 2, hd = 2 * r + hl, pt = (w >> 1) & 1;
#pragma unroll
            for (int q = 0; q < 2; ++q) {
                const int nt = (w & 1) * 2 + q;
                f32x16 acc = ZERO16;
                mma32_ll<64>(acc, XT + (hd * 64 + pt * 32) * 72, 72, BT + nt * 32 * 72, 72, lane);
#pragma unroll
                for (int reg = 0; reg < 16; ++reg) OUT[(hl * 64 + pt * 32 + rowreg(reg, lane)) * 136 + nt * 32 + (lane & 31)] = (bf16)f2bf(acc[reg]);
            }
            __syncthreads();
#pragma unroll
            for (int i = 0; i < 4; ++i) { const int idx = tid + 512 * i, hh = idx >> 10, row = (idx >> 4) & 63, pc = idx & 15;
                *(GAS v4u*)(UM + (size_t)(p.ent0 + (2 * r + hh) * p.estride) * UM_ENT + (size_t)row * 128 + pc * 8) = *(const LAS v4u*)(OUT + (hh * 64 + row) * 136 + pc * 8); }
            __syncthreads();
        }
    } else {
        LAS float* CB = (LAS float*)(L + 73728);
        LAS bf16* WW = (LAS bf16*)(L + 90624);
        LAS float* PART = (LAS float*)(L + 127488);
        LAS float* RS = (LAS float*)(L + 129536);
        bf16x8 hfr[8];
        load_frags8(UM + (size_t)(p.ent0 + (w >> 1) * p.estride) * UM_ENT + (size_t)(w & 1) * 32 * 128, 128, lane, hfr);
        v4u zr[4];
        { const bf16* Zg = WSP(bf16, WS_QZ) + (size_t)rowbase * 1024 + 512 + 256 * g;
#pragma unroll
          for (int i = 0; i < 4; ++i) { const int idx = tid + 512 * i; zr[i] = *(const GAS v4u*)(Zg + (size_t)(idx >> 5) * 1024 + (idx & 31) * 8); } }
        if (w < 4) {
            const int tm = w >> 1, sn = w & 1;
            if (!(tm == 0 && sn == 1)) {
                f32x16 acc = ZERO16;
                mma32_ll<128>(acc, CN + tm * 32 * 136, 136, BN + sn * 32 * 136, 136, lane);
#pragma unroll
                for (int reg = 0; reg < 16; ++reg) CB[(tm * 32 + rowreg(reg, lane)) * 66 + sn * 32 + (lane & 31)] = acc[reg];
            }
        }
        __syncthreads();
        {
            const int hd = tid >> 7, rem = tid & 127, t = rem >> 1, s0 = (rem & 1) * 32;
            const float ct = CUM[hd * 64 + t];
            unsigned pw[16];
#pragma unroll
            for (int j = 0; j < 32; j += 2) {
                const int s = s0 + j;
                const float a = (s <= t) ? CB[t * 66 + s] * __expf(ct - CUM[hd * 64 + s]) * DTV[hd * 64 + s] : 0.f;
                const float b = (s + 1 <= t) ? CB[t * 66 + s + 1] * __expf(ct - CUM[hd * 64 + s + 1]) * DTV[hd * 64 + s + 1] : 0.f;
                pw[j >> 1] = pk2(a, b);
            }
            __syncthreads();
#pragma unroll
            for (int i = 0; i < 4; ++i) { const int idx = tid + 512 * i, zt = idx >> 5, pc = idx & 31;
                *(LAS v4u*)((zt < 32 ? (LAS bf16*)(L + 38912) + zt * 264 : (LAS bf16*)(L + 73728) + (zt - 32) * 264) + pc * 8) = zr[i]; }
            LAS v4u* d = (LAS v4u*)(WW + (hd * 64 + t) * 72 + s0);
            d[0] = (v4u){pw[0], pw[1], pw[2], pw[3]}; d[1] = (v4u){pw[4], pw[5], pw[6], pw[7]}; d[2] = (v4u){pw[8], pw[9], pw[10], pw[11]}; d[3] = (v4u){pw[12], pw[13], pw[14], pw[15]};
        }
        __syncthreads();
        const int hd = w >> 1, pnn = w & 1, head = 4 * g + hd;
        const float Dk = inp(F, 18)[head];
        bf16* QZ = WSP(bf16, WS_QZ);
        const int chn = hd * 64 + pnn * 32 + (lane & 31);
        unsigned yzp[2][8];
#pragma unroll
        for (int tm = 0; tm < 2; ++tm) {
            const LAS bf16* ZL = tm == 0 ? (const LAS bf16*)(L + 38912) : (const LAS bf16*)(L + 73728);
            float sqv[16];
            f32x16 acc = ZERO16;
            mma32_lf8(acc, CN + tm * 32 * 136, 136, hfr, lane);
#pragma unroll
            for (int reg = 0; reg < 16; ++reg) acc[reg] *= __expf(CUM[hd * 64 + tm * 32 + rowreg(reg, lane)]);
            mma32_ll<64>(acc, WW + (hd * 64 + tm * 32) * 72, 72, XT + (hd * 64 + pnn * 32) * 72, 72, lane);
#pragma unroll
            for (int reg = 0; reg < 16; ++reg) {
                const int t = tm * 32 + rowreg(reg, lane);
                const float y = acc[reg] + Dk * bf2f(XT[chn * 72 + t]);
                const float v = y * bf2f(ZL[rowreg(reg, lane) * 264 + chn]);
                if (reg & 1) yzp[tm][reg >> 1] |= f2bf(v) << 16; else yzp[tm][reg >> 1] = f2bf(v);
                sqv[reg] = v * v;
            }
            { int rsel; const float sq = rowsum16(sqv, lane, rsel); if ((lane & 1) == 0) PART[(tm * 32 + rowreg(rsel, lane)) * 8 + w] = sq; }
            asm volatile("" ::: "memory");
        }
        __syncthreads();
        if (tid < 64) { float s = 0.f;
#pragma unroll
            for (int j = 0; j < 8; ++j) s += PART[tid * 8 + j];
            RS[tid] = 1.0f / sqrtf(s * (1.0f / 256.0f) + EPS); }
        __syncthreads();
        const float nw = inp(F, 19)[256 * g + chn];
        LAS bf16* OUT = (LAS bf16*)(L + 2048);
#pragma unroll
        for (int tm = 0; tm < 2; ++tm)
#pragma unroll
            for (int reg = 0; reg < 16; ++reg) { const int t = tm * 32 + rowreg(reg, lane);
                const float v = bf2f((unsigned short)((reg & 1) ? (yzp[tm][reg >> 1] >> 16) : (yzp[tm][reg >> 1] & 0xffffu)));
                OUT[t * 264 + chn] = (bf16)f2bf(v * RS[t] * nw); }
        __syncthreads();
#pragma unroll
        for (int i = 0; i < 4; ++i) { const int idx = tid + 512 * i, row = idx >> 5, pc = idx & 31; *(GAS v4u*)(QZ + (size_t)(rowbase + row) * 1024 + 512 + 256 * g + pc * 8) = *(const LAS v4u*)(OUT + row * 264 + pc * 8); }
        __syncthreads();
    }
}
__device__ __forceinline__ void unpack8(const v4u u, float (&f)[8]) {
    f[0] = bf2f((unsigned short)(u.x & 0xffffu)); f[1] = bf2f((unsigned short)(u.x >> 16)); f[2] = bf2f((unsigned short)(u.y & 0xffffu)); f[3] = bf2f((unsigned short)(u.y >> 16));
    f[4] = bf2f((unsigned short)(u.z & 0xffffu)); f[5] = bf2f((unsigned short)(u.z >> 16)); f[6] = bf2f((unsigned short)(u.w & 0xffffu)); f[7] = bf2f((unsigned short)(u.w >> 16));
}
__device__ __forceinline__ void p4b_scan(Frame& F) {
    const int gt = F.vcu * (NWAVES * 64) + F.tid, NT = F.G * NWAVES * 64;
    const float* ER = WSP(float, WS_ER); const float* EL = WSP(float, WS_EL); const float* DCY = WSP(float, WS_DCY);
    for (int idx = gt; idx < 131072; idx += NT) {
        float S[8];
#pragma unroll
        for (int j = 0; j < 8; ++j) S[j] = 0.f;
        if (idx < 65536) {
            const int bh = idx >> 11, rem = idx & 2047, v = rem >> 4, kd8 = (rem & 15) * 8, b = bh >> 2, h = bh & 3;
            bf16* UTH = UTHP + (size_t)v * 128 + kd8;
            {
                float uu[8]; unpack8(*(const GAS v4u*)(UTH + (size_t)(1024 + h) * UTH_ENT), uu);
                const float* el = EL + (size_t)256 * 512 + 128 * h + kd8;
#pragma unroll
                for (int j = 0; j < 8; ++j) S[j] = el[j] * uu[j];
            }
            for (int c0 = 0; c0 < NCH; c0 += 4) {
                v4u u[4]; f32x4 er[4][2], el[4][2];
#pragma unroll
                for (int q = 0; q < 4; ++q) { const size_t e = (size_t)(b * 32 + c0 + q);
                    u[q] = *(const GAS v4u*)(UTH + (size_t)(bh * 32 + c0 + q) * UTH_ENT);
                    er[q][0] = *(const GAS f32x4*)(ER + e * 512 + 128 * h + kd8); er[q][1] = *(const GAS f32x4*)(ER + e * 512 + 128 * h + kd8 + 4);
                    el[q][0] = *(const GAS f32x4*)(EL + e * 512 + 128 * h + kd8); el[q][1] = *(const GAS f32x4*)(EL + e * 512 + 128 * h + kd8 + 4); }
#pragma unroll
                for (int q = 0; q < 4; ++q) { float uu[8], sp[8]; unpack8(u[q], uu);
#pragma unroll
                    for (int j = 0; j < 8; ++j) { sp[j] = er[q][j >> 2][j & 3] * S[j]; S[j] = el[q][j >> 2][j & 3] * (sp[j] + uu[j]); }
                    *(GAS v4u*)(UTH + (size_t)(bh * 32 + c0 + q) * UTH_ENT) = (v4u){pk2(sp[0], sp[1]), pk2(sp[2], sp[3]), pk2(sp[4], sp[5]), pk2(sp[6], sp[7])}; }
            }
            float* o = OUTP(O_HGP) + ((size_t)bh * 128 + kd8) * 128 + v;
#pragma unroll
            for (int j = 0; j < 8; ++j) o[(size_t)j * 128] = S[j];
        } else {
            const int i2 = idx - 65536, bhd = i2 >> 10, rem = i2 & 1023, p_ = rem >> 4, n8 = (rem & 15) * 8, head = bhd & 7;
            bf16* UM = WSP(bf16, WS_UM) + (size_t)p_ * 128 + n8;
            {   float uu[8]; unpack8(*(const GAS v4u*)(UM + (size_t)(2048 + head) * UM_ENT), uu);
#pragma unroll
                for (int j = 0; j < 8; ++j) S[j] = uu[j]; }
            for (int c0 = 0; c0 < NCH; c0 += 4) {
                v4u u[4]; float d[4];
#pragma unroll
                for (int q = 0; q < 4; ++q) { u[q] = *(const GAS v4u*)(UM + (size_t)(bhd * 32 + c0 + q) * UM_ENT); d[q] = DCY[bhd * 32 + c0 + q]; }
#pragma unroll
                for (int q = 0; q < 4; ++q) { float uu[8], sp[8]; unpack8(u[q], uu);
#pragma unroll
                    for (int j = 0; j < 8; ++j) { sp[j] = S[j]; S[j] = d[q] * S[j] + uu[j]; }
                    *(GAS v4u*)(UM + (size_t)(bhd * 32 + c0 + q) * UM_ENT) = (v4u){pk2(sp[0], sp[1]), pk2(sp[2], sp[3]), pk2(sp[4], sp[5]), pk2(sp[6], sp[7])}; }
            }
            float* o = OUTP(O_SSP) + ((size_t)bhd * 64 + p_) * 128 + n8;
            *(GAS f32x4*)o = (f32x4){S[0], S[1], S[2], S[3]}; *(GAS f32x4*)(o + 4) = (f32x4){S[4], S[5], S[6], S[7]};
        }
    }
}
__device__ __forceinline__ void hgrn_decode(Frame& F, int smp, int h) {
    LAS float* OS = (LAS float*)F.lds;
    LAS float* RED = (LAS float*)(F.lds + 8192);
    const int tid = F.tid, row = ROW_SMP + smp, v4 = (tid & 31) * 4, kg = tid >> 5;
    const float* FZ = WSP(float, WS_FZ); const bf16* VB = WSP(bf16, WS_VB); bf16* QZ = WSP(bf16, WS_QZ); const float* LB = WSP(float, WS_LB);
    const float* Sin = inp(F, 2) + (size_t)(smp * 4 + h) * 16384; float* Sout = OUTP(O_HGS) + (size_t)(smp * 4 + h) * 16384;
    f32x4 vv; { const unsigned long long raw = *(const GAS unsigned long long*)(VB + (size_t)row * 512 + 128 * h + v4);
        vv = (f32x4){bf2f((unsigned short)raw), bf2f((unsigned short)(raw >> 16)), bf2f((unsigned short)(raw >> 32)), bf2f((unsigned short)(raw >> 48))}; }
    f32x4 o = (f32x4){0.f, 0.f, 0.f, 0.f};
    f32x4 st[8]; float fzv[8], lbv[8], qv[8];
#pragma unroll
    for (int j = 0; j < 8; ++j) { const int kd = kg * 8 + j;
        st[j] = *(const GAS f32x4*)(Sin + (size_t)kd * 128 + v4);
        fzv[j] = FZ[(size_t)row * 512 + 128 * h + kd]; lbv[j] = LB[128 * h + kd]; qv[j] = bf2f(QZ[(size_t)row * 1024 + 128 * h + kd]); }
#pragma unroll
    for (int j = 0; j < 8; ++j) {
        const int kd = kg * 8 + j;
        const float sg = sigm(fzv[j]), f = lbv[j] + (1.0f - lbv[j]) * sg, k = (1.0f - lbv[j]) * (1.0f - sg);
        const f32x4 sn = st[j] * f + vv * k;
        *(GAS f32x4*)(Sout + (size_t)kd * 128 + v4) = sn;
        o = o + sn * qv[j];
    }
    *(LAS f32x4*)(OS + kg * 128 + v4) = o;
    __syncthreads();
    float ov = 0.f;
    if (tid < 128) {
#pragma unroll
        for (int j = 0; j < 16; ++j) ov += OS[j * 128 + tid];
        const float sq = wave_sum(ov * ov); if (F.lane == 0) RED[F.wave] = sq;
    }
    __syncthreads();
    if (tid < 128) {
        const float rs = 1.0f / sqrtf((RED[0] + RED[1]) * (1.0f / 128.0f) + EPS);
        const float g = bf2f(WSP(bf16, WS_GB)[(size_t)row * 512 + 128 * h + tid]);
        QZ[(size_t)row * 1024 + 128 * h + tid] = (bf16)f2bf(ov * rs * g);
    }
    __syncthreads();
}
__device__ __forceinline__ void mamba_decode(Frame& F, int smp, int g) {
    LAS float* XS = (LAS float*)F.lds;
    LAS float* YS = (LAS float*)(F.lds + 2048);
    LAS float* RED = (LAS float*)(F.lds + 3072);
    const int tid = F.tid, row = ROW_SMP + smp;
    const bf16* XBC = WSP(bf16, WS_XBC); bf16* QZ = WSP(bf16, WS_QZ);
    {
        const int ch = tid, col = ch < 256 ? 256 * g + ch : ch < 384 ? 512 + 128 * g + (ch - 256) : 768 + 128 * g + (ch - 384);
        const float* cw = inp(F, 14); const float* sc = inp(F, 4) + (size_t)smp * 3 * 1024;
        const float s0 = sc[col], s1 = sc[1024 + col], s2 = sc[2048 + col], cur = bf2f(XBC[(size_t)row * 1024 + col]);
        XS[ch] = silu(inp(F, 15)[col] + cw[col] * s0 + cw[1024 + col] * s1 + cw[2048 + col] * s2 + cw[3072 + col] * cur);
        float* cs = OUTP(O_CVS) + (size_t)smp * 3 * 1024; cs[col] = s1; cs[1024 + col] = s2;
    }
    __syncthreads();
    {
        const int hd = tid >> 7, r = tid & 127, n4 = (r & 31) * 4, pg = r >> 5, head = 4 * g + hd;
        const float dt = WSP(float, WS_DT)[(size_t)row * 8 + head], dA = __expf(-dt * __expf(inp(F, 17)[head])), Dk = inp(F, 18)[head];
        const f32x4 Bv = *(const LAS f32x4*)(XS + 256 + n4), Cv = *(const LAS f32x4*)(XS + 384 + n4);
        const float* Sin = inp(F, 3) + (size_t)(smp * 8 + head) * 8192; float* Sout = OUTP(O_SSS) + (size_t)(smp * 8 + head) * 8192;
        float yv[16]; f32x4 st[16];
#pragma unroll
        for (int j = 0; j < 16; ++j) st[j] = *(const GAS f32x4*)(Sin + (size_t)(pg * 16 + j) * 128 + n4);
#pragma unroll
        for (int j = 0; j < 16; ++j) {
            const int p = pg * 16 + j; const float x = XS[hd * 64 + p];
            const f32x4 sn = st[j] * dA + Bv * (dt * x);
            *(GAS f32x4*)(Sout + (size_t)p * 128 + n4) = sn;
            yv[j] = (sn[0] * Cv[0] + sn[1] * Cv[1]) + (sn[2] * Cv[2] + sn[3] * Cv[3]);
        }
        { int rsel; const float y = rowsum16(yv, F.lane, rsel); if ((r & 1) == 0) { const int p = pg * 16 + rsel; YS[hd * 64 + p] = y + Dk * XS[hd * 64 + p]; } }
    }
    __syncthreads();
    float yz = 0.f;
    if (tid < 256) {
        yz = YS[tid] * bf2f(QZ[(size_t)row * 1024 + 512 + 256 * g + tid]);
        const float sq = wave_sum(yz * yz); if (F.lane == 0) RED[F.wave] = sq;
    }
    __syncthreads();
    if (tid < 256) {
        const float rs = 1.0f / sqrtf(((RED[0] + RED[1]) + (RED[2] + RED[3])) * (1.0f / 256.0f) + EPS);
        QZ[(size_t)row * 1024 + 512 + 256 * g + tid] = (bf16)f2bf(yz * rs * inp(F, 19)[256 * g + tid]);
    }
    __syncthreads();
}
__device__ __forceinline__ void p4a(Frame& F, bool decode) {
    if (decode) {
        for (int j = F.vcu; j < 512; j += F.G) hgrn_decode(F, j >> 2, j & 3);
        for (int j = F.vcu; j < 256; j += F.G) mamba_decode(F, j >> 1, j & 1);
    }
    {   HgRaw raw; int i = F.vcu; if (i < 1028) { const HgP p0 = hg_params(i); hg_load<1>(F, p0, raw); }
        for (; i < 1028; i += F.G) { const int in = i + F.G; hgrn_item<1>(F, hg_params(i), raw, in < 1028, hg_params(in < 1028 ? in : i)); } }
    {   MbRaw raw; int j = F.vcu; if (mb_valid(j, true)) { const MbP p0 = mb_params(F, j); mb_load<1>(F, p0, raw); }
        for (; mb_valid(j, true); j += F.G) { const int jn = j + F.G; const bool hn = mb_valid(jn, true); mamba_item<1>(F, mb_params(F, j), raw, hn, mb_params(F, hn ? jn : j)); } }
}
__device__ __forceinline__ void p4c(Frame& F) {
    {   HgRaw raw; int i = F.vcu; if (i < 1024) { const HgP p0 = hg_params(i); hg_load<3>(F, p0, raw); }
        for (; i < 1024; i += F.G) { const int in = i + F.G; hgrn_item<3>(F, hg_params(i), raw, in < 1024, hg_params(in < 1024 ? in : i)); } }
    {   MbRaw raw; int j = F.vcu; if (j < 512) { const MbP p0 = mb_params(F, j); mb_load<3>(F, p0, raw); }
        for (; j < 512; j += F.G) { const int jn = j + F.G; mamba_item<3>(F, mb_params(F, j), raw, jn < 512, mb_params(F, jn < 512 ? jn : j)); } }
}
#ifndef MK_PER_PHASE
#define MK_PER_PHASE 0
#endif
#ifndef GP_ALIGN
#define GP_ALIGN true
#endif
#ifndef GP_SP2
#define GP_SP2 true
#endif
#ifndef GP_SP2_FINAL
#define GP_SP2_FINAL false
#endif
#ifndef WGM_GU
#define WGM_GU 4
#endif
#ifndef WGM_IN
#define WGM_IN 4
#endif
#ifndef WGM_DN
#define WGM_DN 4
#endif
constexpr int N_PHASES = 13;
struct Args { const float* in[26]; float* out; unsigned char* ws; int ph_lo, ph_hi; };
static_assert(sizeof(Args) == 26 * 8 + 8 + 8 + 8, "Args has no padding");
template <bool SPLIT> __global__ void __launch_bounds__(NWAVES * 64, 2) hymba_fwd(Args args) {
    extern __shared__ __attribute__((aligned(16))) unsigned char lds[];
    Frame F;
    F.lds = (LAS unsigned char*)lds;
    F.MISC = (volatile LAS unsigned*)(F.lds + MISC_OFF);
    F.tid = threadIdx.x; F.lane = F.tid & 63; F.wave = __builtin_amdgcn_readfirstlane(F.tid >> 6);
    F.G = gridDim.x; { const int bx = blockIdx.x; F.vcu = (F.G % 8 == 0) ? (bx % 8) * (F.G / 8) + bx / 8 : bx; }
    F.ws = (GAS unsigned char*)args.ws; F.out = (GAS float*)args.out; F.ctl = (gu32*)(args.ws + WS_CTL);
    for (int u = F.tid; u < (LDS_BYTES - LDSCTL_OFF) / 4; u += NWAVES * 64) ((LAS unsigned*)(F.lds + LDSCTL_OFF))[u] = 0u;
    __syncthreads();
    if (F.tid < 26) ((LAS unsigned long long*)(F.lds + TAB_OFF))[F.tid] = (unsigned long long)args.in[F.tid];
    __syncthreads();
    XcdBarrier bar; bar.bar = (unsigned*)(F.ctl + CW_BAR); bar.x = 0; bar.st = nullptr;
    if (!MK_PER_PHASE) bar = xcd_barrier_post((unsigned*)(F.ctl + CW_BAR), F.MISC + 8);
    const int lo = args.ph_lo, hi = args.ph_hi;
#ifndef PH_MASK
#define PH_MASK 0x1fff
#endif
#define IN(k) (((PH_MASK >> (k)) & 1) && lo <= (k) && (k) < hi)
#ifndef PH_REPEAT
#define PH_REPEAT 0
#endif
#define SEAM(k) do { if (IN(k) && IN((k) + 1)) xcd_barrier(bar); } while (0)
#define PHASE_LOCAL() asm volatile("" : "+s"(F.ws), "+s"(F.out), "+v"(F.tid), "+v"(F.lane), "+s"(F.wave), "+s"(F.vcu), "+s"(F.G))
#define REP(k) for (int rep_ = 0; rep_ < 1 + ((PH_REPEAT >> (k)) & 1); ++rep_)
#define HB WSP(bf16, WS_HB)
#define HH WSP(bf16, WS_H)
#define QZ WSP(bf16, WS_QZ)
#define SS1 WSP(float, WS_SS1)
#define SS2 WSP(float, WS_SS2)
#define SS3 WSP(float, WS_SS3)
#define SS4 WSP(float, WS_SS4)
#define RS2 (WSP(float, WS_SS1) + 32768)
#define RS3 (WSP(float, WS_SS1) + 65536)
#define YP (OUTP(O_YP))
#define HX0 WSP(float, WS_HX0)
#define HX WSP(float, WS_HX)

    constexpr int split = SPLIT ? 1 : 0;
#define SLABS WSP(float, WS_XBC)
    if (IN(0)) REP(0) { if (rep_ == 1) xcd_barrier(bar); PHASE_LOCAL(); p0_prologue(F, split); } SEAM(0);
    if (IN(1)) REP(1) { if (rep_ == 1) xcd_barrier(bar); PHASE_LOCAL();
        pg8::Gemm g{HB, WSP(bf16, WS_WGU1), M, 2 * FF, D, D}; pg8::MixOrder S; S.init(65, 2 * FF, D, F.G, (int)blockIdx.x, 0, WGM_GU);
        pg8::EpiSwiglu E{HH, SS1, LDH, FF / 64};
        pg8::gemm_phase<pg8::EpiSwiglu, pg8::MixOrder, GP_ALIGN, GP_SP2>(F.lds, g, S, E, nullptr);
        if (split && rep_ == 0) {
            const int idle0 = 1430 - 5 * 256;
            if ((int)blockIdx.x >= idle0) { __syncthreads(); const int iw = ((int)blockIdx.x - idle0) * NWAVES + F.wave, nw_ = (256 - idle0) * NWAVES;
                p0_weight_items(F, 2 * P0_I_GU, 3 * P0_I_GU, iw, nw_);
                p0_weight_items(F, 6 * P0_I_GU, 6 * P0_I_GU + P0_I_IN, iw, nw_); }
        }
    } SEAM(1);
    if (IN(2)) REP(2) { if (rep_ == 1) xcd_barrier(bar); PHASE_LOCAL();
        pg8::Gemm g{HH, WSP(bf16, WS_WD1), M, D, FF, LDH}; pg8::MixOrder S; S.init(split ? 64 : 65, D, FF, F.G, (int)blockIdx.x, split, WGM_DN);
        pg8::EpiResid E{HB, nullptr, HX0, HX, HB, SS2, 0.5f, nullptr};
        pg8::gemm_phase<pg8::EpiResid, pg8::MixOrder, GP_ALIGN, GP_SP2>(F.lds, g, S, E, SLABS);
    } SEAM(2);
    if (IN(3)) REP(3) { if (rep_ == 1) xcd_barrier(bar); PHASE_LOCAL(); fix_extra<FF / 128>(F, split, SLABS, HX0, HX, HB, SS2, RS2, 0.5f); } SEAM(3);
    if (IN(4)) REP(4) { if (rep_ == 1) xcd_barrier(bar); PHASE_LOCAL();
        pg8::Gemm g{HB, WSP(bf16, WS_WIN), M, NINP, D, D}; pg8::MixOrder S; S.init(65, NINP, D, F.G, (int)blockIdx.x, 0, WGM_IN);
        pg8::EpiInproj E{RS2, QZ, WSP(float, WS_FZ), WSP(bf16, WS_VB), WSP(bf16, WS_GB), WSP(bf16, WS_XBC), WSP(float, WS_DT), inp(F, 13), inp(F, 16), OUTP(O_CVP), OUTP(O_CVS)};
        pg8::gemm_phase<pg8::EpiInproj, pg8::MixOrder, GP_ALIGN, GP_SP2>(F.lds, g, S, E, nullptr);
        if (split && rep_ == 0) {
            const int idle0 = 975 - 3 * 256;
            if ((int)blockIdx.x >= idle0) { __syncthreads(); const int iw = ((int)blockIdx.x - idle0) * NWAVES + F.wave, nw_ = (256 - idle0) * NWAVES;
                p0_weight_items(F, 6 * P0_I_GU + P0_I_IN, P0_NITEMS, iw, nw_);
                p0_weight_items(F, 3 * P0_I_GU, 6 * P0_I_GU, iw, nw_); }
        }
    } SEAM(4);
    if (IN(5)) REP(5) { if (rep_ == 1) xcd_barrier(bar); PHASE_LOCAL(); p4a(F, rep_ == 0); } SEAM(5);
    if (IN(6)) REP(6) { if (rep_ == 1) xcd_barrier(bar); PHASE_LOCAL(); p4b_scan(F); } SEAM(6);
    if (IN(7)) REP(7) { if (rep_ == 1) xcd_barrier(bar); PHASE_LOCAL(); p4c(F); } SEAM(7);
    if (IN(8)) REP(8) { if (rep_ == 1) xcd_barrier(bar); PHASE_LOCAL();
        pg8::Gemm g{QZ, WSP(bf16, WS_WOUT), M, D, D, D}; pg8::MixOrder S; S.init(split ? 64 : 65, D, D, F.G, (int)blockIdx.x, split, WGM_DN);
        pg8::EpiResid E{HB, nullptr, HX, HX, HB, SS3, 1.0f, nullptr};
        pg8::gemm_phase<pg8::EpiResid, pg8::MixOrder, GP_ALIGN, GP_SP2>(F.lds, g, S, E, SLABS);
    } SEAM(8);
    if (IN(9)) REP(9) { if (rep_ == 1) xcd_barrier(bar); PHASE_LOCAL(); fix_extra<D / 128>(F, split, SLABS, HX, HX, HB, SS3, RS3, 1.0f);
        if (split) { GAS v4u* z = (GAS v4u*)(F.ws + WS_UM); for (int i = F.vcu * (NWAVES * 64) + F.tid; i < 131072; i += F.G * NWAVES * 64) z[i] = (v4u){0u, 0u, 0u, 0u}; } }
    if (IN(10)) REP(10) { if (rep_ == 1) xcd_barrier(bar); PHASE_LOCAL();
        pg8::Gemm g{HB, WSP(bf16, WS_WGU2), M, 2 * FF, D, D}; pg8::MixOrder S; S.init(65, 2 * FF, D, F.G, (int)blockIdx.x, 0, WGM_GU);
        pg8::EpiSwiglu E{HH, RS3, LDH, FF / 64};
        pg8::gemm_phase<pg8::EpiSwiglu, pg8::MixOrder, GP_ALIGN, GP_SP2>(F.lds, g, S, E, nullptr);
    } SEAM(10);
    if (IN(11)) REP(11) { if (rep_ == 1) xcd_barrier(bar); PHASE_LOCAL();
        pg8::Gemm g{HH, WSP(bf16, WS_WD2), M, D, FF, LDH}; pg8::MixOrder S; S.init(split ? 64 : 65, D, FF, F.G, (int)blockIdx.x, split, WGM_DN);
        if constexpr (SPLIT) {
            pg8::EpiResid E{HB, nullptr, HX, HX, HB, SS4, 0.5f, (unsigned long long*)(F.ws + WS_UM)};
            pg8::gemm_phase<pg8::EpiResid, pg8::MixOrder, GP_ALIGN, GP_SP2>(F.lds, g, S, E, SLABS);
            pg8::Unit u; S.next(0, u);
            VM_WAIT(); __syncthreads();
            unsigned long long* gp = (unsigned long long*)(F.ws + WS_UM) + (size_t)u.pm * 256 * 16;
            const bf16* hb = HB + (size_t)u.pm * 256 * 1024 + u.pn * 256 + 4 * F.lane;
            float* yb = YP + (size_t)u.pm * 256 * 1024 + u.pn * 256 + 4 * F.lane;
            const f32x4 w = *(const GAS f32x4*)(inp(F, 25) + u.pn * 256 + 4 * F.lane);
            float tot[8];
            { unsigned long long x[8]; unsigned spins = 0;
              for (;;) { bool ok = true;
#pragma unroll
                  for (int j = 0; j < 8; ++j) { x[j] = __hip_atomic_load(gp + (size_t)F.wave * 512 + F.lane + 64 * j, __ATOMIC_RELAXED, __HIP_MEMORY_SCOPE_AGENT); ok = ok && ((unsigned)(x[j] >> 32) == 1u); }
                  if (__all(ok) || ++spins > (1u << 18)) break; __builtin_amdgcn_s_sleep(4); }
#pragma unroll
              for (int j = 0; j < 8; ++j) { float v = __builtin_bit_cast(float, (unsigned)x[j]); v += __shfl_xor(v, 1); v += __shfl_xor(v, 2); v += __shfl_xor(v, 4); v += __shfl_xor(v, 8); tot[j] = v; } }
            unsigned long long o[32];
#pragma unroll
            for (int i = 0; i < 32; ++i) o[i] = *(const GAS unsigned long long*)(hb + (size_t)(F.wave * 32 + i) * 1024);
#pragma unroll
            for (int r = 0; r < 32; ++r) { const float rs = __builtin_amdgcn_rsqf(__builtin_bit_cast(float, __builtin_amdgcn_readlane(__builtin_bit_cast(int, tot[r >> 2]), (r & 3) * 16)) * (1.0f / 1024.0f) + EPS);
                const unsigned lo = (unsigned)o[r], hi = (unsigned)(o[r] >> 32);
                const f32x4 v = (f32x4){__builtin_bit_cast(float, lo << 16), __builtin_bit_cast(float, lo & 0xffff0000u), __builtin_bit_cast(float, hi << 16), __builtin_bit_cast(float, hi & 0xffff0000u)};
                *(GAS f32x4*)(yb + (size_t)(F.wave * 32 + r) * 1024) = v * rs * w; }
        } else {
            pg8::EpiResid E{HB, YP, HX, HX, nullptr, SS4, 0.5f, nullptr};
            pg8::gemm_phase<pg8::EpiResid, pg8::MixOrder, GP_ALIGN, GP_SP2>(F.lds, g, S, E, SLABS);
        }
    } SEAM(11);
    if (IN(12)) REP(12) { if (rep_ == 1) xcd_barrier(bar); PHASE_LOCAL(); p8_final<FF / 128>(F, split, SLABS); }
#undef SLABS
#undef IN
#undef SEAM
#undef HB
#undef HH
#undef QZ
#undef SS1
#undef SS2
#undef SS3
#undef SS4
#undef RS2
#undef RS3
#undef YP
#undef HX0
#undef HX
}

extern "C" void kernel_launch(void* const* d_in, const int* in_sizes, int n_in, void* d_out, int out_size, void* d_ws, size_t ws_size, hipStream_t stream) {
    static int grid = 0;
    if (grid == 0) {
        if (n_in != 26 || in_sizes[0] != MP * D || (size_t)out_size != O_END || ws_size < WS_END) {
            fprintf(stderr, "kernel_launch: unexpected shapes: n_in %d in0 %d out %d ws %zu; nothing launched\n", n_in, n_in > 0 ? in_sizes[0] : -1, out_size, ws_size); grid = -1; return; }
        int dev = 0, cus = 0, per_cu = 0;
        if (hipGetDevice(&dev) != hipSuccess || hipDeviceGetAttribute(&cus, hipDeviceAttributeMultiprocessorCount, dev) != hipSuccess) { fprintf(stderr, "kernel_launch: device query failed\n"); grid = -1; return; }
        if (hipFuncSetAttribute((const void*)hymba_fwd<true>, hipFuncAttributeMaxDynamicSharedMemorySize, LDS_BYTES) != hipSuccess || hipFuncSetAttribute((const void*)hymba_fwd<false>, hipFuncAttributeMaxDynamicSharedMemorySize, LDS_BYTES) != hipSuccess) { fprintf(stderr, "kernel_launch: hipFuncSetAttribute failed\n"); grid = -1; return; }
        if (hipOccupancyMaxActiveBlocksPerMultiprocessor(&per_cu, cus == 256 ? (const void*)hymba_fwd<true> : (const void*)hymba_fwd<false>, NWAVES * 64, LDS_BYTES) != hipSuccess || per_cu < 1)
            fprintf(stderr, "kernel_launch: note: occupancy query reports %d workgroups per CU\n", per_cu);
        (void)hipGetLastError();
        grid = cus;
    }
    if (grid < 0) return;
    if (hipMemsetAsync((char*)d_ws + WS_CTL, 0, CTL_ZERO_BYTES, stream) != hipSuccess) { fprintf(stderr, "kernel_launch: memset failed\n"); return; }
    Args a{};
    for (int i = 0; i < 26; ++i) a.in[i] = (const float*)d_in[i];
    a.out = (float*)d_out; a.ws = (unsigned char*)d_ws;
#if MK_PER_PHASE
    for (int p = 0; p < N_PHASES; ++p) { a.ph_lo = p; a.ph_hi = p + 1; if (grid == 256) hipLaunchKernelGGL(hymba_fwd<true>, dim3(grid), dim3(NWAVES * 64), LDS_BYTES, stream, a); else hipLaunchKernelGGL(hymba_fwd<false>, dim3(grid), dim3(NWAVES * 64), LDS_BYTES, stream, a); }
#else
    a.ph_lo = 0; a.ph_hi = N_PHASES;
    if (grid == 256) hipLaunchKernelGGL(hymba_fwd<true>, dim3(grid), dim3(NWAVES * 64), LDS_BYTES, stream, a);
    else hipLaunchKernelGGL(hymba_fwd<false>, dim3(grid), dim3(NWAVES * 64), LDS_BYTES, stream, a);
#endif
    const hipError_t le = hipPeekAtLastError();
    if (le != hipSuccess) fprintf(stderr, "kernel_launch: launch failed: %s\n", hipGetErrorName(le));
}
```

Measured before the change: 974.5 us.

## Overlap FFN2 down-proj slices with gate-up GEMM, self-clean barriers, widen epilogue stores

The persistent megakernel now starts the tail-slice down-projection of FFN2 while the gate/up GEMM is still running. It does this through a done-counter that signals when row-tile 64 is finished, and it reorders the MixOrder tiles with a serpentine pattern. Weight-prep items are redistributed across idle workgroups in several phases. The barrier counters are zeroed by the last exiting workgroup, so the host memset is no longer needed. Epilogues use a permuted layout with 16-byte stores, the swiglu and softplus math is rewritten with exp2/log approximations, forget-gate outputs are stored in bf16, and sample conv-state rows are staged through workspace. These changes add cross-workgroup spin-waits and small numerical differences.

```diff
diff --git a/kernel.hip b/kernel.hip
--- a/kernel.hip
+++ b/kernel.hip
@@ -13,19 +13,30 @@
 __host__ __device__ __forceinline__ void stage_rc(int b, int& R, int& C) { const int st = b / 1024, sb = b % 1024, swz = sb ^ (((sb >> 9) & 1) << 5); R = (st >> 1) * 16 + swz / 64; C = (st & 1) * 32 + (swz % 64) / 2; }
 __host__ __device__ __forceinline__ int perm32(int rho) { const int n = rho >> 4, i = rho & 15; return 8 * (i >> 2) + 4 * n + (i & 3); }
 
+constexpr int SLICE_ROWS = 144;
 struct Unit { int pm, pn, k0, nt, kind, slot; };
 struct Gemm { const bf16_t* A; const bf16_t* Bt; int M, N, K, lda; };
 
 struct MixOrder {
-    int nM, nN, nwg, G, c, ppu, npieces, rounds, wgm;
+    int nM, nN, nwg, G, c, ppu, npieces, rounds, wgm, sp_lo = -1;
     __host__ __device__ __forceinline__ void init(int nM_, int N, int K, int G_, int c_, int split, int wgm_) { wgm = wgm_; nM = nM_; nN = N / BM; nwg = nM * nN; G = G_; c = c_; ppu = K / (2 * BK); npieces = split ? nN * ppu : 0; rounds = (nwg + G - 1) / G; }
     __host__ __device__ __forceinline__ bool next(int i, Unit& u) const {
         if (i >= rounds) { const int p = (i - rounds) * G + c; if (p >= npieces) return false; u.pm = nM; u.pn = p / ppu; u.k0 = 2 * (p % ppu); u.nt = 2; u.kind = 1; u.slot = p; return true; }
         const long L = (long)i * G + c; if (L >= nwg) return false;
-        int wgid = (int)L; { const int q = nwg / NXCD, r = nwg % NXCD, xcd = wgid % NXCD, off = wgid / NXCD; wgid = (xcd < r ? xcd * (q + 1) : r * (q + 1) + (xcd - r) * q) + off; }
-        const int nig = wgm * nN, gid = wgid / nig, fm = gid * wgm, gsz = (nM - fm) < wgm ? (nM - fm) : wgm;
-        u.pm = fm + ((wgid % nig) % gsz); u.pn = (wgid % nig) / gsz; u.k0 = 0; u.nt = 2 * ppu; u.kind = 0; u.slot = 0; return true;
-    }
+        int wgid = (int)L; int nMe = nM, nwge = nwg;
+        if (sp_lo >= 0) {
+            const int span = (nN + 7) & ~7; nMe = nM - 1; nwge = nMe * nN;
+            if (wgid >= sp_lo && wgid < sp_lo + nN) { u.pm = nM - 1; u.pn = wgid - sp_lo; u.k0 = 0; u.nt = 2 * ppu; u.kind = 0; u.slot = 0; return true; }
+            wgid = wgid < sp_lo ? wgid : wgid < sp_lo + span ? nwge - (span - nN) + (wgid - sp_lo - nN) : wgid - span;
+        } { const int q = nwge / NXCD, r = nwge % NXCD, xcd = wgid % NXCD, off = wgid / NXCD; wgid = (xcd < r ? xcd * (q + 1) : r * (q + 1) + (xcd - r) * q) + off; }
+        const int nig = wgm * nN, gid = wgid / nig, fm = gid * wgm, gsz = (nMe - fm) < wgm ? (nMe - fm) : wgm;
+        u.pm = fm + ((wgid % nig) % gsz); u.pn = (wgid % nig) / gsz; if (gid & 1) u.pn = nN - 1 - u.pn;
+        u.k0 = 0; u.nt = 2 * ppu; u.kind = 0; u.slot = 0; return true;
+    }
+};
+struct SliceOrder {
+    int pm_, ppu, p;
+    __host__ __device__ __forceinline__ bool next(int i, Unit& u) const { if (i != 0 || p < 0) return false; u.pm = pm_; u.pn = p / ppu; u.k0 = 2 * (p % ppu); u.nt = 2; u.kind = 1; u.slot = p; return true; }
 };
 
 __device__ __forceinline__ unsigned cvt_pk_bf16(float lo, float hi) { unsigned r; asm volatile("v_cvt_pk_bf16_f32 %0, %1, %2" : "=v"(r) : "v"(lo), "v"(hi)); return r; }
@@ -53,12 +64,12 @@
 #pragma unroll
             for (int m = 0; m < 4; ++m) {
                 const int row = row0 + ai * HALF + m * 16;
-                const float rs = rs8[ai * 4 + m];
+                const float rs = rs8[ai * 4 + m], rs2 = rs * rs, ce = rs * -1.44269504f;
                 float h[8];
 #pragma unroll
                 for (int n = 0; n < 2; ++n)
 #pragma unroll
-                    for (int j = 0; j < 4; ++j) { const float g = acc[ai][0][m][n][j] * rs, up = acc[ai][1][m][n][j] * rs; h[n * 4 + j] = silu_f(g) * up; }
+                    for (int j = 0; j < 4; ++j) { const float g = acc[ai][0][m][n][j], up = acc[ai][1][m][n][j]; h[n * 4 + j] = (g * up) * rs2 * __builtin_amdgcn_rcpf(1.0f + __builtin_amdgcn_exp2f(g * ce)); }
                 u32x4 w; w.x = cvt_pk_bf16(h[0], h[1]); w.y = cvt_pk_bf16(h[2], h[3]); w.z = cvt_pk_bf16(h[4], h[5]); w.w = cvt_pk_bf16(h[6], h[7]);
                 if (ldh) *(u32x4*)(H + (size_t)row * ldh + col0) = w;
                 else *(u32x4*)(H + ((size_t)((row >> 8) * nkt + (col0 >> 6)) * 256 + (row & 255)) * 64 + (col0 & 63)) = w;
@@ -67,20 +78,18 @@
 };
 
 struct EpiResid {
-    static constexpr bool PERM = false, AFTER_DRAIN = false;
+    static constexpr bool PERM = true, AFTER_DRAIN = false;
     const bf16_t* RB; float* D0;
     const float* RX; float* DX;
     bf16_t* HB; float* SS; float scale; unsigned long long* gran;
     __device__ __forceinline__ void operator()(const f32x4 (&acc)[2][2][4][2], const Unit& u, int wr, int wc, int fr, int fq) const {
-        const int col0 = u.pn * BM + wc * 32 + 4 * fq;
+        const int col0 = u.pn * BM + wc * 32 + 8 * fq;
         if (u.pm < 64) {
             const bf16_t* rb = RB + (size_t)u.pm * BM * 1024; float* db = D0 ? D0 + (size_t)u.pm * BM * 1024 : nullptr;
-            u32x2 rn[2][2];
+            u32x4 rn[2];
             { const size_t off0 = (size_t)(wr * 64 + fr) * 1024 + col0;
 #pragma unroll
-              for (int bj = 0; bj < 2; ++bj)
-#pragma unroll
-                  for (int n = 0; n < 2; ++n) rn[bj][n] = *(const u32x2*)(rb + off0 + bj * HALF + n * 16); }
+              for (int bj = 0; bj < 2; ++bj) rn[bj] = *(const u32x4*)(rb + off0 + bj * HALF); }
 #pragma unroll
             for (int ai = 0; ai < 2; ++ai)
 #pragma unroll
@@ -88,29 +97,24 @@
                     int lrow = ai * HALF + wr * 64 + m * 16 + fr;
                     asm volatile("" : "+v"(lrow));
                     const size_t off = (size_t)lrow * 1024 + col0;
-                    u32x2 rc[2][2];
-#pragma unroll
-                    for (int bj = 0; bj < 2; ++bj)
-#pragma unroll
-                        for (int n = 0; n < 2; ++n) rc[bj][n] = rn[bj][n];
+                    u32x4 rc[2];
+#pragma unroll
+                    for (int bj = 0; bj < 2; ++bj) rc[bj] = rn[bj];
                     if (ai * 4 + m < 7) { const int nx = ai * 4 + m + 1; int lnx = (nx >> 2) * HALF + wr * 64 + (nx & 3) * 16 + fr; asm volatile("" : "+v"(lnx));
                         const size_t offn = (size_t)lnx * 1024 + col0;
 #pragma unroll
-                        for (int bj = 0; bj < 2; ++bj)
-#pragma unroll
-                            for (int n = 0; n < 2; ++n) rn[bj][n] = *(const u32x2*)(rb + offn + bj * HALF + n * 16); }
+                        for (int bj = 0; bj < 2; ++bj) rn[bj] = *(const u32x4*)(rb + offn + bj * HALF); }
                     float sq = 0.f;
 #pragma unroll
-                    for (int bj = 0; bj < 2; ++bj)
-#pragma unroll
-                        for (int n = 0; n < 2; ++n) {
-                            const u32x2 rr = rc[bj][n];
-                            const f32x4 r = (f32x4){__builtin_bit_cast(float, rr.x << 16), __builtin_bit_cast(float, rr.x & 0xffff0000u), __builtin_bit_cast(float, rr.y << 16), __builtin_bit_cast(float, rr.y & 0xffff0000u)};
-                            const f32x4 o = r + acc[ai][bj][m][n] * scale;
-                            if (db) *(f32x4*)(db + off + bj * HALF + n * 16) = o;
-                            sq += (o[0] * o[0] + o[1] * o[1]) + (o[2] * o[2] + o[3] * o[3]);
-                            if (HB) { u32x2 w; w.x = cvt_pk_bf16(o[0], o[1]); w.y = cvt_pk_bf16(o[2], o[3]); *(u32x2*)(HB + ((size_t)u.pm * BM + lrow) * 1024 + col0 + bj * HALF + n * 16) = w; }
-                        }
+                    for (int bj = 0; bj < 2; ++bj) {
+                        const u32x4 rr = rc[bj];
+                        const f32x4 r0 = (f32x4){__builtin_bit_cast(float, rr.x << 16), __builtin_bit_cast(float, rr.x & 0xffff0000u), __builtin_bit_cast(float, rr.y << 16), __builtin_bit_cast(float, rr.y & 0xffff0000u)};
+                        const f32x4 r1 = (f32x4){__builtin_bit_cast(float, rr.z << 16), __builtin_bit_cast(float, rr.z & 0xffff0000u), __builtin_bit_cast(float, rr.w << 16), __builtin_bit_cast(float, rr.w & 0xffff0000u)};
+                        const f32x4 o0 = r0 + acc[ai][bj][m][0] * scale, o1 = r1 + acc[ai][bj][m][1] * scale;
+                        if (db) { *(f32x4*)(db + off + bj * HALF) = o0; *(f32x4*)(db + off + bj * HALF + 4) = o1; }
+                        sq += ((o0[0] * o0[0] + o0[1] * o0[1]) + (o0[2] * o0[2] + o0[3] * o0[3])) + ((o1[0] * o1[0] + o1[1] * o1[1]) + (o1[2] * o1[2] + o1[3] * o1[3]));
+                        if (HB) { u32x4 w; w.x = cvt_pk_bf16(o0[0], o0[1]); w.y = cvt_pk_bf16(o0[2], o0[3]); w.z = cvt_pk_bf16(o1[0], o1[1]); w.w = cvt_pk_bf16(o1[2], o1[3]); *(u32x4*)(HB + ((size_t)u.pm * BM + lrow) * 1024 + col0 + bj * HALF) = w; }
+                    }
                     sq += __shfl_xor(sq, 16); sq += __shfl_xor(sq, 32);
                     if (fq == 0) { if (gran) __hip_atomic_store(gran + ((size_t)u.pm * BM + lrow) * 16 + u.pn * 4 + wc, (1ull << 32) | (unsigned long long)__builtin_bit_cast(unsigned, sq), __ATOMIC_RELAXED, __HIP_MEMORY_SCOPE_AGENT);
                         else SS[((size_t)u.pm * BM + lrow) * 16 + u.pn * 4 + wc] = sq; }
@@ -126,14 +130,12 @@
                     const size_t off = (size_t)lrow * 1024 + col0;
                     float sq = 0.f;
 #pragma unroll
-                    for (int bj = 0; bj < 2; ++bj)
-#pragma unroll
-                        for (int n = 0; n < 2; ++n) {
-                            const f32x4 o = *(const f32x4*)(RX + off + bj * HALF + n * 16) + acc[ai][bj][m][n] * scale;
-                            *(f32x4*)(DX + off + bj * HALF + n * 16) = o;
-                            sq += (o[0] * o[0] + o[1] * o[1]) + (o[2] * o[2] + o[3] * o[3]);
-                            if (HB) { u32x2 w; w.x = cvt_pk_bf16(o[0], o[1]); w.y = cvt_pk_bf16(o[2], o[3]); *(u32x2*)(HB + ((size_t)u.pm * BM + lrow) * 1024 + col0 + bj * HALF + n * 16) = w; }
-                        }
+                    for (int bj = 0; bj < 2; ++bj) {
+                        const f32x4 o0 = *(const f32x4*)(RX + off + bj * HALF) + acc[ai][bj][m][0] * scale, o1 = *(const f32x4*)(RX + off + bj * HALF + 4) + acc[ai][bj][m][1] * scale;
+                        *(f32x4*)(DX + off + bj * HALF) = o0; *(f32x4*)(DX + off + bj * HALF + 4) = o1;
+                        sq += ((o0[0] * o0[0] + o0[1] * o0[1]) + (o0[2] * o0[2] + o0[3] * o0[3])) + ((o1[0] * o1[0] + o1[1] * o1[1]) + (o1[2] * o1[2] + o1[3] * o1[3]));
+                        if (HB) { u32x4 w; w.x = cvt_pk_bf16(o0[0], o0[1]); w.y = cvt_pk_bf16(o0[2], o0[3]); w.z = cvt_pk_bf16(o1[0], o1[1]); w.w = cvt_pk_bf16(o1[2], o1[3]); *(u32x4*)(HB + ((size_t)u.pm * BM + lrow) * 1024 + col0 + bj * HALF) = w; }
+                    }
                     sq += __shfl_xor(sq, 16); sq += __shfl_xor(sq, 32);
                     if (fq == 0) SS[((size_t)u.pm * BM + lrow) * 16 + u.pn * 4 + wc] = sq;
                     asm volatile("" ::: "memory");
@@ -142,9 +144,10 @@
     }
 };
 
+constexpr int CVS_PITCH = 1088;
 struct EpiInproj {
     static constexpr bool PERM = true, AFTER_DRAIN = false;
-    const float* RSTD; bf16_t* QZ; float* FZ; bf16_t* VB; bf16_t* GB; bf16_t* XBC; float* DT;
+    const float* RSTD; bf16_t* QZ; bf16_t* FZ; bf16_t* VB; bf16_t* GB; bf16_t* XBC; float* DT;
     const float* hgn; const float* dtb; float* convp; float* convs;
     __device__ __forceinline__ void operator()(const f32x4 (&acc)[2][2][4][2], const Unit& u, int wr, int wc, int fr, int fq) const {
         const int type = u.pn;
@@ -152,6 +155,12 @@
         float rs8[8];
 #pragma unroll
         for (int i = 0; i < 8; ++i) rs8[i] = RSTD[row0 + (i >> 2) * HALF + (i & 3) * 16];
+        f32x4 pre[4];
+        if (type >= 6 && type < 8) {
+#pragma unroll
+            for (int bj = 0; bj < 2; ++bj) { const int col = 256 * (type - 6) + 128 * bj + 32 * wc + 8 * fq; pre[2 * bj] = *(const f32x4*)(hgn + col); pre[2 * bj + 1] = *(const f32x4*)(hgn + col + 4); }
+        } else if (type == 14) { pre[0] = *(const f32x4*)dtb; pre[1] = *(const f32x4*)(dtb + 4); pre[2] = pre[0]; pre[3] = pre[1]; }
+        else { pre[0] = pre[1] = pre[2] = pre[3] = (f32x4){0.f, 0.f, 0.f, 0.f}; }
 #pragma unroll
         for (int ai = 0; ai < 2; ++ai)
 #pragma unroll
@@ -174,15 +183,15 @@
                         *(u32x4*)(QZ + (size_t)row * 1024 + col) = w;
                     } else if (type < 4) {
                         const int col = 256 * (type - 2) + c0;
-                        *(f32x4*)(FZ + (size_t)row * 512 + col) = (f32x4){v[0], v[1], v[2], v[3]};
-                        *(f32x4*)(FZ + (size_t)row * 512 + col + 4) = (f32x4){v[4], v[5], v[6], v[7]};
+                        u32x4 w; w.x = cvt_pk_bf16(v[0], v[1]); w.y = cvt_pk_bf16(v[2], v[3]); w.z = cvt_pk_bf16(v[4], v[5]); w.w = cvt_pk_bf16(v[6], v[7]);
+                        *(u32x4*)(FZ + (size_t)row * 512 + col) = w;
                     } else if (type < 6) {
                         const int col = 256 * (type - 4) + c0;
                         u32x4 w; w.x = cvt_pk_bf16(v[0], v[1]); w.y = cvt_pk_bf16(v[2], v[3]); w.z = cvt_pk_bf16(v[4], v[5]); w.w = cvt_pk_bf16(v[6], v[7]);
                         *(u32x4*)(VB + (size_t)row * 512 + col) = w;
                     } else if (type < 8) {
                         const int col = 256 * (type - 6) + c0;
-                        const f32x4 n0 = *(const f32x4*)(hgn + col), n1 = *(const f32x4*)(hgn + col + 4);
+                        const f32x4 n0 = pre[2 * bj], n1 = pre[2 * bj + 1];
 #pragma unroll
                         for (int j = 0; j < 4; ++j) { v[j] = silu_f(v[j]) * n0[j]; v[4 + j] = silu_f(v[4 + j]) * n1[j]; }
                         u32x4 w; w.x = cvt_pk_bf16(v[0], v[1]); w.y = cvt_pk_bf16(v[2], v[3]); w.z = cvt_pk_bf16(v[4], v[5]); w.w = cvt_pk_bf16(v[6], v[7]);
@@ -193,13 +202,15 @@
                         *(u32x4*)(XBC + (size_t)row * 1024 + col) = w;
                         float* cs = nullptr;
                         if (row < 16384) { const int t = row & 2047; if (t >= 2045) cs = convp + ((size_t)(row >> 11) * 3 + (t - 2045)) * 1024 + col; }
-                        else if (row >= 16400 && row < 16528) cs = convs + ((size_t)(row - 16400) * 3 + 2) * 1024 + col;
+                        else if (row >= 16400 && row < 16528) cs = convs + (size_t)(row - 16400) * CVS_PITCH + col;
                         if (cs) { *(f32x4*)cs = (f32x4){v[0], v[1], v[2], v[3]}; *(f32x4*)(cs + 4) = (f32x4){v[4], v[5], v[6], v[7]}; }
                     } else {
                         if (bj == 0 && wc == 0 && fq == 0) {
                             float d[8];
 #pragma unroll
-                            for (int j = 0; j < 8; ++j) { const float x = v[j] + dtb[j]; d[j] = x > 20.f ? x : log1pf(__expf(x)); }
+                            for (int j = 0; j < 8; ++j) { const float x = v[j] + pre[j >> 2][j & 3], e = __expf(-fabsf(x));
+                                const float l = e < 0.01f ? e * (1.0f + e * (-0.5f + e * (0.33333334f - 0.25f * e))) : __logf(1.0f + e);
+                                d[j] = fmaxf(x, 0.f) + l; }
                             *(f32x4*)(DT + (size_t)row * 8) = (f32x4){d[0], d[1], d[2], d[3]};
                             *(f32x4*)(DT + (size_t)row * 8 + 4) = (f32x4){d[4], d[5], d[6], d[7]};
                         }
@@ -209,7 +220,7 @@
     }
 };
 template <class Epi, class Sched, bool ALIGN_EPI = false, bool SP2 = false>
-__device__ __forceinline__ void gemm_phase(PG8_LAS unsigned char* lds, const Gemm g, const Sched& S, const Epi& E, float* slab) {
+__device__ __forceinline__ void gemm_phase(PG8_LAS unsigned char* lds, const Gemm g, const Sched& S, const Epi& E, float* slab, unsigned* done_cnt = nullptr, int done_pm = -1) {
     int tid_ = threadIdx.x; asm volatile("" : "+v"(tid_));
     const int tid = tid_, wid = __builtin_amdgcn_readfirstlane(tid >> 6), lane = tid & 63, wr = wid >> 2, wc = wid & 3, fr = lane & 15, fq = lane >> 4;
     const int K = g.K;
@@ -304,15 +315,20 @@
             for (int a = 0; a < 2; ++a)
 #pragma unroll
                 for (int m = 0; m < 4; ++m) {
+                    if (a * HALF + wr * 64 + m * 16 >= SLICE_ROWS) continue;
                     int lrow = a * HALF + wr * 64 + m * 16 + fr; asm volatile("" : "+v"(lrow));
-                    float* rp = sb + (size_t)lrow * 256 + wc * 32 + 4 * fq;
+                    float* rp = sb + (size_t)lrow * 256 + wc * 32 + (Epi::PERM ? 8 : 4) * fq;
 #pragma unroll
                     for (int b = 0; b < 2; ++b)
 #pragma unroll
-                        for (int n = 0; n < 2; ++n) *(f32x4*)(rp + b * HALF + n * 16) = acc[a][b][m][n];
+                        for (int n = 0; n < 2; ++n) *(f32x4*)(rp + b * HALF + n * (Epi::PERM ? 4 : 16)) = acc[a][b][m][n];
                 }
         } else {
             E(acc, cur, wr, wc, fr, fq);
+            if (done_cnt != nullptr && cur.pm == done_pm) {
+                PG8_WAIT_V(0); PG8_BAR;
+                if (tid == 0) { __builtin_amdgcn_fence(__ATOMIC_RELEASE, "agent"); PG8_WAIT_V(0); (void)__hip_atomic_fetch_add(done_cnt, 1u, __ATOMIC_RELAXED, __HIP_MEMORY_SCOPE_AGENT); }
+            }
         }
         if (!has_next) break;
 #pragma unroll
@@ -371,6 +387,7 @@
 constexpr size_t WS_LB = 246 * MiB + 512 * KiB;
 constexpr size_t WS_HX0 = 247 * MiB, WS_HX = 248 * MiB;
 constexpr size_t WS_SS1 = 249 * MiB, WS_SS2 = 250 * MiB + 256 * KiB, WS_SS3 = 251 * MiB + 512 * KiB, WS_SS4 = 252 * MiB + 768 * KiB;
+constexpr size_t WS_CVS = 254 * MiB;
 constexpr size_t WS_END = 256 * MiB;
 constexpr size_t UTH_ENT = 128 * 128;
 constexpr size_t UM_ENT = 64 * 128;
@@ -403,7 +420,18 @@
 #define XB_XGEN(j)  (2304 + 64 * (j))
 #define XB_TOP      3328
 #define XB_TOPGEN   3392
-#define XCD_BAR_WORDS 3456
+#define XB_EXIT     3456
+#define XB_T64      3520
+#define XB_WD2      3584
+#define XB_T64A     3648
+#define XB_WD1      3712
+#define XCD_BAR_WORDS 3776
+#ifndef SELF_CLEAN
+#define SELF_CLEAN 1
+#endif
+#if SELF_CLEAN
+__device__ unsigned g_xbar[XCD_BAR_WORDS];
+#endif
 #define XB_SPIN_CAP (1u << 18)
 
 __device__ __forceinline__ unsigned xb_ld(unsigned* p)              { return __hip_atomic_load(p, __ATOMIC_RELAXED, __HIP_MEMORY_SCOPE_AGENT); }
@@ -588,20 +616,24 @@
         }
 #undef ROWSRC
     }
-    if (gw == 0) { float* LB = WSP(float, WS_LB); const float* l = inp(F, 6);
-        for (int c = lane; c < 512; c += 64) LB[c] = 1.0f / (1.0f + __expf(l[512 + c] - l[c])); }
+    if (gw >= NGW - 8) { float* LB = WSP(float, WS_LB); const float* l = inp(F, 6);
+        const int c = (gw - (NGW - 8)) * 64 + lane; LB[c] = 1.0f / (1.0f + __expf(l[512 + c] - l[c])); }
 }
 template <int ppu> __device__ __forceinline__ void fix_extra(Frame& F, int split, const float* slab, const float* RX, float* DX, bf16* HB, const float* SS, float* RSTD, float scale) {
     const int lane = F.lane;
+    {   const int nrows = split ? MP : M;
+        for (int r0 = F.vcu * 64; r0 < nrows; r0 += F.G * 64) { const int r = r0 + lane; if (F.wave == NWAVES - 1 && r < nrows) RSTD[r] = pg8::row_rstd(SS, r); } }
     if (split) {
         LAS float* red = (LAS float*)F.lds;
         for (int lr = F.vcu; lr < 256; lr += F.G) {
             if (F.wave < 4) {
                 const int j = F.wave;
                 const float* sp = slab + (size_t)j * ppu * 65536 + (size_t)lr * 256 + 4 * lane; f32x4 sum = (f32x4){0.f, 0.f, 0.f, 0.f};
+                f32x4 v = (f32x4){0.f, 0.f, 0.f, 0.f};
+                if (lr < pg8::SLICE_ROWS) {
 #pragma unroll
                 for (int p = 0; p < ppu; ++p) sum = sum + *(const GAS f32x4*)(sp + (size_t)p * 65536);
-                const f32x4 v = ((const GAS f32x4*)(RX + (size_t)lr * 1024))[lane + 64 * j] + sum * scale;
+                v = ((const GAS f32x4*)(RX + (size_t)lr * 1024))[lane + 64 * j] + sum * scale; }
                 const float ss = wave_sum((v[0] * v[0] + v[1] * v[1]) + (v[2] * v[2] + v[3] * v[3]));
                 ((GAS f32x4*)(DX + (size_t)lr * 1024))[lane + 64 * j] = v;
                 ((GAS unsigned long long*)(HB + (size_t)(MP + lr) * 1024))[lane + 64 * j] = (unsigned long long)pk2(v[0], v[1]) | ((unsigned long long)pk2(v[2], v[3]) << 32);
@@ -612,8 +644,7 @@
             __syncthreads();
         }
     }
-    const int gt = F.vcu * (NWAVES * 64) + F.tid, NT = F.G * NWAVES * 64, nrows = split ? MP : M;
-    for (int r = gt; r < nrows; r += NT) RSTD[r] = pg8::row_rstd(SS, r);
+
 }
 template <int ppu> __device__ __forceinline__ void p8_final(Frame& F, int split, const float* slab) {
     const int gw = F.vcu * NWAVES + F.wave, NGW = F.G * NWAVES, lane = F.lane;
@@ -621,6 +652,26 @@
     f32x4 w[4];
 #pragma unroll
     for (int j = 0; j < 4; ++j) w[j] = ((const GAS f32x4*)nf)[lane + 64 * j];
+    if (split && F.G >= NSMP) {
+        const int s = (int)blockIdx.x;
+        if (s < NSMP) {
+            const int lr = NMETA + s, j = F.wave & 3, hf = F.wave >> 2;
+            LAS f32x4* part = (LAS f32x4*)F.lds; LAS float* red = (LAS float*)(F.lds + 8192);
+            const float* sp = slab + (size_t)j * ppu * 65536 + (size_t)lr * 256 + 4 * lane; f32x4 sum = (f32x4){0.f, 0.f, 0.f, 0.f};
+            constexpr int ph = (ppu + 1) / 2;
+#pragma unroll
+            for (int p = 0; p < ph; ++p) { const int pp = hf * ph + p; if (pp < ppu) sum = sum + *(const GAS f32x4*)(sp + (size_t)pp * 65536); }
+            part[F.wave * 64 + lane] = sum;
+            __syncthreads();
+            f32x4 v = (f32x4){0.f, 0.f, 0.f, 0.f};
+            if (hf == 0) { v = ((const GAS f32x4*)(WSP(float, WS_HX) + (size_t)lr * D))[lane + 64 * j] + (part[j * 64 + lane] + part[(j + 4) * 64 + lane]) * 0.5f;
+                const float ss = wave_sum((v[0] * v[0] + v[1] * v[1]) + (v[2] * v[2] + v[3] * v[3])); if (lane == 0) red[j] = ss; }
+            __syncthreads();
+            if (hf == 0) { const float rs = __builtin_amdgcn_rsqf(((red[0] + red[1]) + (red[2] + red[3])) * (1.0f / 1024.0f) + EPS);
+                ((GAS f32x4*)(OUTP(O_YS) + (size_t)s * D))[lane + 64 * j] = v * rs * w[j]; }
+        }
+        return;
+    }
     for (int m = split ? MP + gw : gw; m < MP + NSMP; m += NGW) {
         if (m < MP) {
             float* p = OUTP(O_YP) + (size_t)m * D;
@@ -680,12 +731,12 @@
     else { const int h = i - 1024; p.rowbase = ROW_META; p.h = h; p.nvalid = NMETA; p.ent = 1024 + h; p.eidx = 256; }
     return p;
 }
-struct HgRaw { f32x4 fz[4]; v4u vb[2]; v4u qz[2]; v4u gb[2]; };
+struct HgRaw { v4u fz[2]; v4u vb[2]; v4u qz[2]; v4u gb[2]; };
 template <int PASS> __device__ __forceinline__ void hg_load(Frame& F, const HgP& p, HgRaw& r) {
     const int tid = F.tid;
-    const float* FZ = WSP(float, WS_FZ) + (size_t)p.rowbase * 512 + 128 * p.h;
-#pragma unroll
-    for (int i = 0; i < 4; ++i) { const int idx = tid + 512 * i; r.fz[i] = *(const GAS f32x4*)(FZ + (size_t)(idx >> 5) * 512 + (idx & 31) * 4); }
+    const bf16* FZ = WSP(bf16, WS_FZ) + (size_t)p.rowbase * 512 + 128 * p.h;
+#pragma unroll
+    for (int i = 0; i < 2; ++i) { const int idx = tid + 512 * i; r.fz[i] = *(const GAS v4u*)(FZ + (size_t)(idx >> 4) * 512 + (idx & 15) * 8); }
     const bf16* VB = WSP(bf16, WS_VB) + (size_t)p.rowbase * 512 + 128 * p.h;
 #pragma unroll
     for (int i = 0; i < 2; ++i) { const int idx = tid + 512 * i; r.vb[i] = *(const GAS v4u*)(VB + (size_t)(idx >> 4) * 512 + (idx & 15) * 8); }
@@ -711,7 +762,9 @@
     const int tid = F.tid, lane = F.lane, w = F.wave, c = tid & 127, rg = tid >> 7;
     const int rowbase = p.rowbase, h = p.h;
 #pragma unroll
-    for (int i = 0; i < 4; ++i) { const int idx = tid + 512 * i; *(LAS f32x4*)(FZL + (idx >> 5) * 132 + (idx & 31) * 4) = raw.fz[i]; }
+    for (int i = 0; i < 2; ++i) { const int idx = tid + 512 * i; const v4u u = raw.fz[i]; LAS float* d = FZL + (idx >> 4) * 132 + (idx & 15) * 8;
+        *(LAS f32x4*)d = (f32x4){__builtin_bit_cast(float, u.x << 16), __builtin_bit_cast(float, u.x & 0xffff0000u), __builtin_bit_cast(float, u.y << 16), __builtin_bit_cast(float, u.y & 0xffff0000u)};
+        *(LAS f32x4*)(d + 4) = (f32x4){__builtin_bit_cast(float, u.z << 16), __builtin_bit_cast(float, u.z & 0xffff0000u), __builtin_bit_cast(float, u.w << 16), __builtin_bit_cast(float, u.w & 0xffff0000u)}; }
 #pragma unroll
     for (int i = 0; i < 2; ++i) { const int idx = tid + 512 * i; *(LAS v4u*)(VL + (idx >> 4) * 136 + (idx & 15) * 8) = raw.vb[i]; if (PASS == 3) *(LAS v4u*)(QN + (idx >> 4) * 136 + (idx & 15) * 8) = raw.qz[i]; }
     v4u gbr[2]; if (PASS == 3) { gbr[0] = raw.gb[0]; gbr[1] = raw.gb[1]; }
@@ -1004,9 +1057,10 @@
     f[4] = bf2f((unsigned short)(u.z & 0xffffu)); f[5] = bf2f((unsigned short)(u.z >> 16)); f[6] = bf2f((unsigned short)(u.w & 0xffffu)); f[7] = bf2f((unsigned short)(u.w >> 16));
 }
 __device__ __forceinline__ void p4b_scan(Frame& F) {
-    const int gt = F.vcu * (NWAVES * 64) + F.tid, NT = F.G * NWAVES * 64;
+    const int gt0 = F.vcu * (NWAVES * 64) + F.tid, NT = F.G * NWAVES * 64;
     const float* ER = WSP(float, WS_ER); const float* EL = WSP(float, WS_EL); const float* DCY = WSP(float, WS_DCY);
-    for (int idx = gt; idx < 131072; idx += NT) {
+    for (int gt = gt0; gt < 131072; gt += NT) {
+        const int idx = (NT == 131072) ? ((F.wave < 4 ? 0 : 65536) + (gt >> 9) * 256 + (gt & 255)) : gt;
         float S[8];
 #pragma unroll
         for (int j = 0; j < 8; ++j) S[j] = 0.f;
@@ -1060,7 +1114,7 @@
     LAS float* OS = (LAS float*)F.lds;
     LAS float* RED = (LAS float*)(F.lds + 8192);
     const int tid = F.tid, row = ROW_SMP + smp, v4 = (tid & 31) * 4, kg = tid >> 5;
-    const float* FZ = WSP(float, WS_FZ); const bf16* VB = WSP(bf16, WS_VB); bf16* QZ = WSP(bf16, WS_QZ); const float* LB = WSP(float, WS_LB);
+    const bf16* FZ = WSP(bf16, WS_FZ); const bf16* VB = WSP(bf16, WS_VB); bf16* QZ = WSP(bf16, WS_QZ); const float* LB = WSP(float, WS_LB);
     const float* Sin = inp(F, 2) + (size_t)(smp * 4 + h) * 16384; float* Sout = OUTP(O_HGS) + (size_t)(smp * 4 + h) * 16384;
     f32x4 vv; { const unsigned long long raw = *(const GAS unsigned long long*)(VB + (size_t)row * 512 + 128 * h + v4);
         vv = (f32x4){bf2f((unsigned short)raw), bf2f((unsigned short)(raw >> 16)), bf2f((unsigned short)(raw >> 32)), bf2f((unsigned short)(raw >> 48))}; }
@@ -1069,7 +1123,7 @@
 #pragma unroll
     for (int j = 0; j < 8; ++j) { const int kd = kg * 8 + j;
         st[j] = *(const GAS f32x4*)(Sin + (size_t)kd * 128 + v4);
-        fzv[j] = FZ[(size_t)row * 512 + 128 * h + kd]; lbv[j] = LB[128 * h + kd]; qv[j] = bf2f(QZ[(size_t)row * 1024 + 128 * h + kd]); }
+        fzv[j] = bf2f(FZ[(size_t)row * 512 + 128 * h + kd]); lbv[j] = LB[128 * h + kd]; qv[j] = bf2f(QZ[(size_t)row * 1024 + 128 * h + kd]); }
 #pragma unroll
     for (int j = 0; j < 8; ++j) {
         const int kd = kg * 8 + j;
@@ -1138,21 +1192,46 @@
     }
     __syncthreads();
 }
-__device__ __forceinline__ void p4a(Frame& F, bool decode) {
-    if (decode) {
+#define PHASE_LOCAL_F(F) asm volatile("" : "+s"(F.ws), "+s"(F.out), "+v"(F.tid), "+v"(F.lane), "+s"(F.wave), "+s"(F.vcu), "+s"(F.G))
+__device__ __forceinline__ void p4a_decode(Frame& F) {
+    if (F.G == 256) {
+        const int v = F.vcu;
+        if (v >= 4) { hgrn_decode(F, v >> 2, v & 3); hgrn_decode(F, (v + 256) >> 2, (v + 256) & 3); }
+        if (v >= 8 && v < 16) { const int j = v < 12 ? v - 8 : 256 + (v - 12); hgrn_decode(F, j >> 2, j & 3); }
+        if (v != 4 && v != 5) mamba_decode(F, v >> 1, v & 1);
+        if (v == 6 || v == 7) mamba_decode(F, (v - 2) >> 1, (v - 2) & 1);
+    } else {
         for (int j = F.vcu; j < 512; j += F.G) hgrn_decode(F, j >> 2, j & 3);
         for (int j = F.vcu; j < 256; j += F.G) mamba_decode(F, j >> 1, j & 1);
     }
-    {   HgRaw raw; int i = F.vcu; if (i < 1028) { const HgP p0 = hg_params(i); hg_load<1>(F, p0, raw); }
-        for (; i < 1028; i += F.G) { const int in = i + F.G; hgrn_item<1>(F, hg_params(i), raw, in < 1028, hg_params(in < 1028 ? in : i)); } }
-    {   MbRaw raw; int j = F.vcu; if (mb_valid(j, true)) { const MbP p0 = mb_params(F, j); mb_load<1>(F, p0, raw); }
-        for (; mb_valid(j, true); j += F.G) { const int jn = j + F.G; const bool hn = mb_valid(jn, true); mamba_item<1>(F, mb_params(F, j), raw, hn, mb_params(F, hn ? jn : j)); } }
+}
+__device__ __forceinline__ void p4a_hg(Frame& F) {
+    HgRaw raw; int i = F.vcu; if (i < 1028) { const HgP p0 = hg_params(i); hg_load<1>(F, p0, raw); }
+    for (; i < 1028; i += F.G) { const int in = i + F.G; hgrn_item<1>(F, hg_params(i), raw, in < 1028, hg_params(in < 1028 ? in : i)); }
+}
+__device__ __forceinline__ void p4a_mb(Frame& F) {
+    MbRaw raw; int j = F.vcu; if (mb_valid(j, true)) { const MbP p0 = mb_params(F, j); mb_load<1>(F, p0, raw); }
+    for (; mb_valid(j, true); j += F.G) { const int jn = j + F.G; const bool hn = mb_valid(jn, true); mamba_item<1>(F, mb_params(F, j), raw, hn, mb_params(F, hn ? jn : j)); }
+}
+__device__ __forceinline__ void p4a_pass1(Frame& F) {
+    if ((F.vcu >> 3) & 1) { p4a_mb(F); __syncthreads(); PHASE_LOCAL_F(F); p4a_hg(F); }
+    else { p4a_hg(F); __syncthreads(); PHASE_LOCAL_F(F); p4a_mb(F); }
+}
+__device__ __forceinline__ void p4a(Frame& F, bool decode) {
+    if (decode) p4a_decode(F);
+    p4a_pass1(F);
+}
+__device__ __forceinline__ void p4c_hg(Frame& F) {
+    HgRaw raw; int i = F.vcu; if (i < 1024) { const HgP p0 = hg_params(i); hg_load<3>(F, p0, raw); }
+    for (; i < 1024; i += F.G) { const int in = i + F.G; hgrn_item<3>(F, hg_params(i), raw, in < 1024, hg_params(in < 1024 ? in : i)); }
+}
+__device__ __forceinline__ void p4c_mb(Frame& F) {
+    MbRaw raw; int j = F.vcu; if (j < 512) { const MbP p0 = mb_params(F, j); mb_load<3>(F, p0, raw); }
+    for (; j < 512; j += F.G) { const int jn = j + F.G; mamba_item<3>(F, mb_params(F, j), raw, jn < 512, mb_params(F, jn < 512 ? jn : j)); }
 }
 __device__ __forceinline__ void p4c(Frame& F) {
-    {   HgRaw raw; int i = F.vcu; if (i < 1024) { const HgP p0 = hg_params(i); hg_load<3>(F, p0, raw); }
-        for (; i < 1024; i += F.G) { const int in = i + F.G; hgrn_item<3>(F, hg_params(i), raw, in < 1024, hg_params(in < 1024 ? in : i)); } }
-    {   MbRaw raw; int j = F.vcu; if (j < 512) { const MbP p0 = mb_params(F, j); mb_load<3>(F, p0, raw); }
-        for (; j < 512; j += F.G) { const int jn = j + F.G; mamba_item<3>(F, mb_params(F, j), raw, jn < 512, mb_params(F, jn < 512 ? jn : j)); } }
+    if ((F.vcu >> 3) & 1) { p4c_mb(F); __syncthreads(); PHASE_LOCAL_F(F); p4c_hg(F); }
+    else { p4c_hg(F); __syncthreads(); PHASE_LOCAL_F(F); p4c_mb(F); }
 }
 #ifndef MK_PER_PHASE
 #define MK_PER_PHASE 0
@@ -1190,8 +1269,13 @@
     __syncthreads();
     if (F.tid < 26) ((LAS unsigned long long*)(F.lds + TAB_OFF))[F.tid] = (unsigned long long)args.in[F.tid];
     __syncthreads();
-    XcdBarrier bar; bar.bar = (unsigned*)(F.ctl + CW_BAR); bar.x = 0; bar.st = nullptr;
-    if (!MK_PER_PHASE) bar = xcd_barrier_post((unsigned*)(F.ctl + CW_BAR), F.MISC + 8);
+#if SELF_CLEAN
+    unsigned* const barw = g_xbar;
+#else
+    unsigned* const barw = (unsigned*)(F.ctl + CW_BAR);
+#endif
+    XcdBarrier bar; bar.bar = barw; bar.x = 0; bar.st = nullptr;
+    if (!MK_PER_PHASE) bar = xcd_barrier_post(barw, F.MISC + 8);
     const int lo = args.ph_lo, hi = args.ph_hi;
 #ifndef PH_MASK
 #define PH_MASK 0x1fff
@@ -1203,6 +1287,9 @@
 #define SEAM(k) do { if (IN(k) && IN((k) + 1)) xcd_barrier(bar); } while (0)
 #define PHASE_LOCAL() asm volatile("" : "+s"(F.ws), "+s"(F.out), "+v"(F.tid), "+v"(F.lane), "+s"(F.wave), "+s"(F.vcu), "+s"(F.G))
 #define REP(k) for (int rep_ = 0; rep_ < 1 + ((PH_REPEAT >> (k)) & 1); ++rep_)
+#ifndef SKEW_TICKS
+#define SKEW_TICKS 1200
+#endif
 #define HB WSP(bf16, WS_HB)
 #define HH WSP(bf16, WS_H)
 #define QZ WSP(bf16, WS_QZ)
@@ -1222,51 +1309,115 @@
     if (IN(1)) REP(1) { if (rep_ == 1) xcd_barrier(bar); PHASE_LOCAL();
         pg8::Gemm g{HB, WSP(bf16, WS_WGU1), M, 2 * FF, D, D}; pg8::MixOrder S; S.init(65, 2 * FF, D, F.G, (int)blockIdx.x, 0, WGM_GU);
         pg8::EpiSwiglu E{HH, SS1, LDH, FF / 64};
-        pg8::gemm_phase<pg8::EpiSwiglu, pg8::MixOrder, GP_ALIGN, GP_SP2>(F.lds, g, S, E, nullptr);
+        if constexpr (SPLIT && SELF_CLEAN && !MK_PER_PHASE) {
+            S.sp_lo = 152;
+            const int idle0 = 1430 - 5 * 256;
+            if ((int)blockIdx.x >= idle0) { const int iw = ((int)blockIdx.x - idle0) * NWAVES + F.wave, nw_ = (256 - idle0) * NWAVES;
+                p0_weight_items(F, 2 * P0_I_GU, 3 * P0_I_GU, iw, nw_);
+                asm volatile("s_waitcnt vmcnt(0)" ::: "memory"); __syncthreads();
+                if (F.tid == 0) { __builtin_amdgcn_fence(__ATOMIC_RELEASE, "agent"); asm volatile("s_waitcnt vmcnt(0)" ::: "memory"); (void)xb_add(&barw[XB_WD1], 1u); }
+                __syncthreads(); }
+            pg8::gemm_phase<pg8::EpiSwiglu, pg8::MixOrder, GP_ALIGN, GP_SP2>(F.lds, g, S, E, nullptr, &barw[XB_T64A], 64);
+            const int piece = (int)blockIdx.x - idle0;
+            if (piece >= 0 && piece < 4 * (FF / 128)) {
+                if (F.tid == 0) { XB_SPIN(xb_ld(&barw[XB_T64A]) < (unsigned)(2 * FF / 256) || xb_ld(&barw[XB_WD1]) < (unsigned)(256 - idle0), barw);
+                    __builtin_amdgcn_fence(__ATOMIC_ACQUIRE, "agent"); asm volatile("s_waitcnt vmcnt(0)" ::: "memory"); }
+                __syncthreads();
+                pg8::Gemm g2{HH, WSP(bf16, WS_WD1), M, D, FF, LDH}; pg8::SliceOrder S2{64, FF / 128, piece};
+                pg8::EpiResid E2{HB, nullptr, HX0, HX, HB, SS2, 0.5f, nullptr};
+                pg8::gemm_phase<pg8::EpiResid, pg8::SliceOrder, GP_ALIGN, GP_SP2>(F.lds, g2, S2, E2, SLABS);
+            }
+            if ((int)blockIdx.x >= idle0) {
+                __syncthreads();
+                constexpr int W_ALL = 2 * (256 - (1430 - 5 * 256)) * NWAVES;
+                p0_weight_items(F, 6 * P0_I_GU, 6 * P0_I_GU + W_ALL, ((int)blockIdx.x - idle0) * NWAVES + F.wave, (256 - idle0) * NWAVES);
+                const int ns0 = idle0 + 4 * (FF / 128);
+                if ((int)blockIdx.x >= ns0) p0_weight_items(F, 6 * P0_I_GU + W_ALL, 6 * P0_I_GU + P0_I_IN, ((int)blockIdx.x - ns0) * NWAVES + F.wave, (256 - ns0) * NWAVES);
+            }
+        } else {
         if (split && rep_ == 0) {
             const int idle0 = 1430 - 5 * 256;
-            if ((int)blockIdx.x >= idle0) { __syncthreads(); const int iw = ((int)blockIdx.x - idle0) * NWAVES + F.wave, nw_ = (256 - idle0) * NWAVES;
+            if ((int)blockIdx.x >= idle0) { const int iw = ((int)blockIdx.x - idle0) * NWAVES + F.wave, nw_ = (256 - idle0) * NWAVES;
                 p0_weight_items(F, 2 * P0_I_GU, 3 * P0_I_GU, iw, nw_);
-                p0_weight_items(F, 6 * P0_I_GU, 6 * P0_I_GU + P0_I_IN, iw, nw_); }
+                p0_weight_items(F, 6 * P0_I_GU, 6 * P0_I_GU + P0_I_IN, iw, nw_); __syncthreads(); }
+        }
+        pg8::gemm_phase<pg8::EpiSwiglu, pg8::MixOrder, GP_ALIGN, GP_SP2>(F.lds, g, S, E, nullptr);
         }
     } SEAM(1);
     if (IN(2)) REP(2) { if (rep_ == 1) xcd_barrier(bar); PHASE_LOCAL();
-        pg8::Gemm g{HH, WSP(bf16, WS_WD1), M, D, FF, LDH}; pg8::MixOrder S; S.init(split ? 64 : 65, D, FF, F.G, (int)blockIdx.x, split, WGM_DN);
+        constexpr bool HANDOFF = SPLIT && SELF_CLEAN && !MK_PER_PHASE;
+        pg8::Gemm g{HH, WSP(bf16, WS_WD1), M, D, FF, LDH}; pg8::MixOrder S; S.init(split ? 64 : 65, D, FF, F.G, (int)blockIdx.x, HANDOFF ? 0 : split, WGM_DN);
         pg8::EpiResid E{HB, nullptr, HX0, HX, HB, SS2, 0.5f, nullptr};
         pg8::gemm_phase<pg8::EpiResid, pg8::MixOrder, GP_ALIGN, GP_SP2>(F.lds, g, S, E, SLABS);
+        if (!HANDOFF && split && rep_ == 0 && (int)blockIdx.x >= 4 * (FF / 128)) {
+            __syncthreads(); const int iw = ((int)blockIdx.x - 4 * (FF / 128)) * NWAVES + F.wave, nw_ = (256 - 4 * (FF / 128)) * NWAVES;
+            p0_weight_items(F, 6 * P0_I_GU + P0_I_IN, P0_NITEMS, iw, nw_);
+            p0_weight_items(F, 3 * P0_I_GU, 3 * P0_I_GU + P0_I_GU / 2, iw, nw_); }
     } SEAM(2);
-    if (IN(3)) REP(3) { if (rep_ == 1) xcd_barrier(bar); PHASE_LOCAL(); fix_extra<FF / 128>(F, split, SLABS, HX0, HX, HB, SS2, RS2, 0.5f); } SEAM(3);
+    if (IN(3)) REP(3) { if (rep_ == 1) xcd_barrier(bar); PHASE_LOCAL(); fix_extra<FF / 128>(F, split, SLABS, HX0, HX, HB, SS2, RS2, 0.5f);
+    } SEAM(3);
     if (IN(4)) REP(4) { if (rep_ == 1) xcd_barrier(bar); PHASE_LOCAL();
         pg8::Gemm g{HB, WSP(bf16, WS_WIN), M, NINP, D, D}; pg8::MixOrder S; S.init(65, NINP, D, F.G, (int)blockIdx.x, 0, WGM_IN);
-        pg8::EpiInproj E{RS2, QZ, WSP(float, WS_FZ), WSP(bf16, WS_VB), WSP(bf16, WS_GB), WSP(bf16, WS_XBC), WSP(float, WS_DT), inp(F, 13), inp(F, 16), OUTP(O_CVP), OUTP(O_CVS)};
-        pg8::gemm_phase<pg8::EpiInproj, pg8::MixOrder, GP_ALIGN, GP_SP2>(F.lds, g, S, E, nullptr);
+        pg8::EpiInproj E{RS2, QZ, WSP(bf16, WS_FZ), WSP(bf16, WS_VB), WSP(bf16, WS_GB), WSP(bf16, WS_XBC), WSP(float, WS_DT), inp(F, 13), inp(F, 16), OUTP(O_CVP), WSP(float, WS_CVS)};
         if (split && rep_ == 0) {
             const int idle0 = 975 - 3 * 256;
-            if ((int)blockIdx.x >= idle0) { __syncthreads(); const int iw = ((int)blockIdx.x - idle0) * NWAVES + F.wave, nw_ = (256 - idle0) * NWAVES;
-                p0_weight_items(F, 6 * P0_I_GU + P0_I_IN, P0_NITEMS, iw, nw_);
-                p0_weight_items(F, 3 * P0_I_GU, 6 * P0_I_GU, iw, nw_); }
-        }
+            if ((int)blockIdx.x >= idle0) { const int iw = ((int)blockIdx.x - idle0) * NWAVES + F.wave, nw_ = (256 - idle0) * NWAVES;
+                if constexpr (SPLIT && SELF_CLEAN && !MK_PER_PHASE) { p0_weight_items(F, 6 * P0_I_GU + P0_I_IN, P0_NITEMS, iw, nw_); p0_weight_items(F, 3 * P0_I_GU, 3 * P0_I_GU + P0_I_GU / 2, iw, nw_); }
+                p0_weight_items(F, 3 * P0_I_GU + P0_I_GU / 2, 4 * P0_I_GU, iw, nw_); __syncthreads(); }
+        }
+        pg8::gemm_phase<pg8::EpiInproj, pg8::MixOrder, GP_ALIGN, GP_SP2>(F.lds, g, S, E, nullptr);
     } SEAM(4);
-    if (IN(5)) REP(5) { if (rep_ == 1) xcd_barrier(bar); PHASE_LOCAL(); p4a(F, rep_ == 0); } SEAM(5);
+    if (IN(5)) REP(5) { if (rep_ == 1) xcd_barrier(bar); PHASE_LOCAL();
+        for (int r = F.vcu; r < NSMP; r += F.G) if (F.tid < 256)
+            *(GAS f32x4*)(OUTP(O_CVS) + ((size_t)r * 3 + 2) * 1024 + 4 * F.tid) = *(const GAS f32x4*)(WSP(float, WS_CVS) + (size_t)r * pg8::CVS_PITCH + 4 * F.tid);
+        p4a(F, rep_ == 0); } SEAM(5);
     if (IN(6)) REP(6) { if (rep_ == 1) xcd_barrier(bar); PHASE_LOCAL(); p4b_scan(F); } SEAM(6);
     if (IN(7)) REP(7) { if (rep_ == 1) xcd_barrier(bar); PHASE_LOCAL(); p4c(F); } SEAM(7);
     if (IN(8)) REP(8) { if (rep_ == 1) xcd_barrier(bar); PHASE_LOCAL();
         pg8::Gemm g{QZ, WSP(bf16, WS_WOUT), M, D, D, D}; pg8::MixOrder S; S.init(split ? 64 : 65, D, D, F.G, (int)blockIdx.x, split, WGM_DN);
         pg8::EpiResid E{HB, nullptr, HX, HX, HB, SS3, 1.0f, nullptr};
         pg8::gemm_phase<pg8::EpiResid, pg8::MixOrder, GP_ALIGN, GP_SP2>(F.lds, g, S, E, SLABS);
+        if (split && rep_ == 0 && (int)blockIdx.x >= 4 * (D / 128)) {
+            __syncthreads(); const int iw = ((int)blockIdx.x - 4 * (D / 128)) * NWAVES + F.wave, nw_ = (256 - 4 * (D / 128)) * NWAVES;
+            p0_weight_items(F, 4 * P0_I_GU, 5 * P0_I_GU, iw, nw_); }
     } SEAM(8);
     if (IN(9)) REP(9) { if (rep_ == 1) xcd_barrier(bar); PHASE_LOCAL(); fix_extra<D / 128>(F, split, SLABS, HX, HX, HB, SS3, RS3, 1.0f);
         if (split) { GAS v4u* z = (GAS v4u*)(F.ws + WS_UM); for (int i = F.vcu * (NWAVES * 64) + F.tid; i < 131072; i += F.G * NWAVES * 64) z[i] = (v4u){0u, 0u, 0u, 0u}; } }
+    SEAM(9);
     if (IN(10)) REP(10) { if (rep_ == 1) xcd_barrier(bar); PHASE_LOCAL();
         pg8::Gemm g{HB, WSP(bf16, WS_WGU2), M, 2 * FF, D, D}; pg8::MixOrder S; S.init(65, 2 * FF, D, F.G, (int)blockIdx.x, 0, WGM_GU);
         pg8::EpiSwiglu E{HH, RS3, LDH, FF / 64};
+        if constexpr (SPLIT && SELF_CLEAN && !MK_PER_PHASE) {
+            S.sp_lo = 152;
+            const int idle0 = 1430 - 5 * 256;
+            if ((int)blockIdx.x >= idle0) { const int iw = ((int)blockIdx.x - idle0) * NWAVES + F.wave, nw_ = (256 - idle0) * NWAVES;
+                p0_weight_items(F, 5 * P0_I_GU, 6 * P0_I_GU, iw, nw_);
+                asm volatile("s_waitcnt vmcnt(0)" ::: "memory"); __syncthreads();
+                if (F.tid == 0) { __builtin_amdgcn_fence(__ATOMIC_RELEASE, "agent"); asm volatile("s_waitcnt vmcnt(0)" ::: "memory"); (void)xb_add(&barw[XB_WD2], 1u); } }
+            pg8::gemm_phase<pg8::EpiSwiglu, pg8::MixOrder, GP_ALIGN, GP_SP2>(F.lds, g, S, E, nullptr, &barw[XB_T64], 64);
+            const int piece = (int)blockIdx.x - idle0;
+            if (piece >= 0 && piece < 4 * (FF / 128)) {
+                if (F.tid == 0) { XB_SPIN(xb_ld(&barw[XB_T64]) < (unsigned)(2 * FF / 256) || xb_ld(&barw[XB_WD2]) < (unsigned)(256 - idle0), barw);
+                    __builtin_amdgcn_fence(__ATOMIC_ACQUIRE, "agent"); asm volatile("s_waitcnt vmcnt(0)" ::: "memory"); }
+                __syncthreads();
+                pg8::Gemm g2{HH, WSP(bf16, WS_WD2), M, D, FF, LDH}; pg8::SliceOrder S2{64, FF / 128, piece};
+                pg8::EpiResid E2{HB, nullptr, HX, HX, HB, SS4, 0.5f, nullptr};
+                pg8::gemm_phase<pg8::EpiResid, pg8::SliceOrder, GP_ALIGN, GP_SP2>(F.lds, g2, S2, E2, SLABS);
+            }
+        } else {
+        if (split && rep_ == 0 && (int)blockIdx.x >= 1430 - 5 * 256) {
+            const int idle0 = 1430 - 5 * 256; const int iw = ((int)blockIdx.x - idle0) * NWAVES + F.wave, nw_ = (256 - idle0) * NWAVES;
+            p0_weight_items(F, 5 * P0_I_GU, 6 * P0_I_GU, iw, nw_); __syncthreads(); }
         pg8::gemm_phase<pg8::EpiSwiglu, pg8::MixOrder, GP_ALIGN, GP_SP2>(F.lds, g, S, E, nullptr);
+        }
     } SEAM(10);
     if (IN(11)) REP(11) { if (rep_ == 1) xcd_barrier(bar); PHASE_LOCAL();
-        pg8::Gemm g{HH, WSP(bf16, WS_WD2), M, D, FF, LDH}; pg8::MixOrder S; S.init(split ? 64 : 65, D, FF, F.G, (int)blockIdx.x, split, WGM_DN);
+        pg8::Gemm g{HH, WSP(bf16, WS_WD2), M, D, FF, LDH}; pg8::MixOrder S; S.init(split ? 64 : 65, D, FF, F.G, (int)blockIdx.x, (SPLIT && SELF_CLEAN && !MK_PER_PHASE) ? 0 : split, WGM_DN);
         if constexpr (SPLIT) {
             pg8::EpiResid E{HB, nullptr, HX, HX, HB, SS4, 0.5f, (unsigned long long*)(F.ws + WS_UM)};
             pg8::gemm_phase<pg8::EpiResid, pg8::MixOrder, GP_ALIGN, GP_SP2>(F.lds, g, S, E, SLABS);
+            if constexpr (SELF_CLEAN && !MK_PER_PHASE) {
+                PHASE_LOCAL(); p8_final<FF / 128>(F, split, SLABS); PHASE_LOCAL(); }
             pg8::Unit u; S.next(0, u);
             VM_WAIT(); __syncthreads();
             unsigned long long* gp = (unsigned long long*)(F.ws + WS_UM) + (size_t)u.pm * 256 * 16;
@@ -1293,8 +1444,20 @@
             pg8::EpiResid E{HB, YP, HX, HX, nullptr, SS4, 0.5f, nullptr};
             pg8::gemm_phase<pg8::EpiResid, pg8::MixOrder, GP_ALIGN, GP_SP2>(F.lds, g, S, E, SLABS);
         }
-    } SEAM(11);
+    }
+    if constexpr (!(SPLIT && SELF_CLEAN && !MK_PER_PHASE)) {
+    SEAM(11);
     if (IN(12)) REP(12) { if (rep_ == 1) xcd_barrier(bar); PHASE_LOCAL(); p8_final<FF / 128>(F, split, SLABS); }
+    }
+#if SELF_CLEAN
+    if (!MK_PER_PHASE) { __syncthreads();
+        if (F.tid < 64) { unsigned last = 0u;
+            if (F.tid == 0) last = (xb_add(&barw[XB_EXIT], 1u) + 1u == (unsigned)F.G) ? 1u : 0u;
+            last = (unsigned)__builtin_amdgcn_readfirstlane((int)last);
+            if (last) { const int l = F.tid;
+                const int w = l < 16 ? XB_XCNT(l) : l < 32 ? XB_XSUB(l - 16) : l < 48 ? XB_XGEN(l - 32) : l == 48 ? XB_TOP : l == 49 ? XB_TOPGEN : l == 50 ? XB_TMO : l == 51 ? XB_EXIT : l == 52 ? XB_T64 : l == 53 ? XB_WD2 : l == 54 ? XB_T64A : XB_WD1;
+                if (l < 56) __hip_atomic_store(&barw[w], 0u, __ATOMIC_RELAXED, __HIP_MEMORY_SCOPE_AGENT); } } }
+#endif
 #undef SLABS
 #undef IN
 #undef SEAM
@@ -1326,7 +1489,9 @@
         grid = cus;
     }
     if (grid < 0) return;
+#if !SELF_CLEAN || MK_PER_PHASE
     if (hipMemsetAsync((char*)d_ws + WS_CTL, 0, CTL_ZERO_BYTES, stream) != hipSuccess) { fprintf(stderr, "kernel_launch: memset failed\n"); return; }
+#endif
     Args a{};
     for (int i = 0; i < 26; ++i) a.in[i] = (const float*)d_in[i];
     a.out = (float*)d_out; a.ws = (unsigned char*)d_ws;
```

After: 887.0 us. 1.1x faster.
